# Kernel optimization log

Hardware: AMD Instinct MI355X
Metric: run time of the kernel (lower is better)

## Reference

```python
"""Hybrid autoregressive decoder trunk: DEPTH pre-norm residual layers. Each layer has a
parallel gated token-mixer block (dilated sliding-window attention | RWKV-7 time mixing |
S5 complex-diagonal SSM + GLU) fed by one combined input projection. The branches are
projected to D_MODEL, merged by per-channel sigmoid gates and passed through one output
projection. A SwiGLU FFN follows, and a final RMSNorm closes the trunk. All mixers are causal.

Inputs: x (BATCH, SEQ, D_MODEL) float32; per-layer parameters stacked on a leading DEPTH axis.
Output: (BATCH, SEQ, D_MODEL).
"""
import math
import jax
import jax.numpy as jnp
from jax import lax

D_MODEL = 1024
BATCH = 8
SEQ = 4096
DEPTH = 2

HEAD_DIM = 64
ATTN_WIDTH = 3 * D_MODEL // 8
ATTN_HEADS = ATTN_WIDTH // HEAD_DIM
ATTN_GROUPS = ((128, 1), (512, 4), (2048, 16))
ATTN_HEADS_PER_GROUP = ATTN_HEADS // len(ATTN_GROUPS)
RWKV_WIDTH = 3 * D_MODEL // 8
RWKV_HEADS = RWKV_WIDTH // HEAD_DIM
DECAY_LORA = 64
AAA_LORA = 64
GATE_LORA = 128
RWKV_IN = 3 * RWKV_WIDTH + DECAY_LORA + AAA_LORA + GATE_LORA
RWKV_SPLITS = (RWKV_WIDTH, 2 * RWKV_WIDTH, 3 * RWKV_WIDTH,
               3 * RWKV_WIDTH + DECAY_LORA, 3 * RWKV_WIDTH + DECAY_LORA + AAA_LORA)
GN_EPS = 64e-5
SSM_WIDTH = D_MODEL // 4
SSM_GROUP_CH = 16
SSM_GROUPS = SSM_WIDTH // SSM_GROUP_CH
SSM_STATE = 64
STEP_MIN = 1e-3
STEP_MAX = 1e-1
N_BRANCH = 3
ATTN_IN = 3 * ATTN_WIDTH
RWKV_OFF = ATTN_IN
SSM_OFF = RWKV_OFF + RWKV_IN
GATE_OFF = SSM_OFF + SSM_WIDTH
N_IN = GATE_OFF + N_BRANCH * D_MODEL
FFN_HIDDEN = ((8 * D_MODEL + 3 * 256 - 1) // (3 * 256)) * 256
NORM_EPS = 1e-6


def rmsnorm(z, gain):
    zf = z.astype(jnp.float32)
    y = zf * lax.rsqrt(jnp.mean(zf * zf, axis=-1, keepdims=True) + NORM_EPS) * gain.astype(jnp.float32)
    return y.astype(z.dtype)


def token_shift(z):
    return jnp.pad(z, ((0, 0), (1, 0), (0, 0)))[:, :-1]


def dilated_window_attention(q, k, v, window, dilation):
    """Causal dilated window: query t attends t - j*dilation, j = 0..window//dilation.
    q, k, v: (B, S, H, E). Returns output (B, S, H, E) and log softmax denominator (B, S, H)."""
    bsz, s, h, e = q.shape
    n_back = window // dilation
    span = n_back * dilation
    s_pad = -(-s // span) * span
    nb = s_pad // span

    def blocks(z):
        z = jnp.pad(z, ((0, 0), (0, s_pad - s), (0, 0), (0, 0)))
        return z.reshape(bsz, nb, n_back, dilation, h, e)

    def with_prev(z):
        prev = jnp.pad(z, ((0, 0), (1, 0), (0, 0), (0, 0), (0, 0), (0, 0)))[:, :-1]
        return jnp.concatenate([prev, z], axis=2)

    qb = blocks(q).astype(jnp.float32)
    kb = with_prev(blocks(k)).astype(jnp.float32)
    vb = with_prev(blocks(v)).astype(jnp.float32)
    scores = jnp.einsum('bnqrhe,bnkrhe->bnrhqk', qb, kb) * (e ** -0.5)
    qi = jnp.arange(n_back)[:, None]
    kj = jnp.arange(2 * n_back)[None, :]
    band = (kj >= qi) & (kj <= qi + n_back)
    has_prev = (jnp.arange(nb) > 0)[:, None, None] | (jnp.arange(2 * n_back) >= n_back)[None, None, :]
    mask = band[None] & has_prev
    scores = jnp.where(mask[None, :, None, None], scores, -jnp.inf)
    mx = jnp.max(scores, axis=-1, keepdims=True)
    p = jnp.exp(scores - mx)
    den = jnp.sum(p, axis=-1, keepdims=True)
    out = jnp.einsum('bnrhqk,bnkrhe->bnqrhe', p / den, vb)
    lse = (mx + jnp.log(den))[..., 0]
    out = out.reshape(bsz, s_pad, h, e)[:, :s]
    lse = jnp.transpose(lse, (0, 1, 4, 2, 3)).reshape(bsz, s_pad, h)[:, :s]
    return out, lse


def dilated_mixture_attention(p_attn):
    """p_attn: (B, S, 3*ATTN_WIDTH) -> (B, S, ATTN_WIDTH). Group outputs weighted by
    their softmax denominators (normalised over groups per position and head slot)."""
    bsz, s, _ = p_attn.shape
    q, k, v = (t.reshape(bsz, s, ATTN_HEADS, HEAD_DIM) for t in jnp.split(p_attn, 3, axis=-1))
    outs, lses = [], []
    for g, (window, dilation) in enumerate(ATTN_GROUPS):
        hs = slice(g * ATTN_HEADS_PER_GROUP, (g + 1) * ATTN_HEADS_PER_GROUP)
        o, lse = dilated_window_attention(q[:, :, hs], k[:, :, hs], v[:, :, hs], window, dilation)
        outs.append(o)
        lses.append(lse)
    alpha = jax.nn.softmax(jnp.stack(lses, axis=0), axis=0)
    o = jnp.concatenate([o_g * alpha[g][..., None] for g, o_g in enumerate(outs)], axis=2)
    return o.reshape(bsz, s, ATTN_WIDTH)


def wkv7_scan(r, w, k, v, a, b):
    """RWKV-7 state recurrence per head, S (value x key):
    S_t = S_{t-1} diag(w_t) + (S_{t-1} a_t) b_t^T + v_t k_t^T,  y_t = S_t r_t.
    All inputs (B, S, H, E) float32; returns (B, S, H, E)."""
    bsz, _, h, e = r.shape

    def step(state, inp):
        r_t, w_t, k_t, v_t, a_t, b_t = inp
        sa = jnp.einsum('bhij,bhj->bhi', state, a_t)
        state = (state * w_t[:, :, None, :] + sa[..., None] * b_t[:, :, None, :]
                 + v_t[..., None] * k_t[:, :, None, :])
        return state, jnp.einsum('bhij,bhj->bhi', state, r_t)

    xs = tuple(jnp.moveaxis(t, 1, 0) for t in (r, w, k, v, a, b))
    _, y = lax.scan(step, jnp.zeros((bsz, h, e, e), jnp.float32), xs)
    return jnp.moveaxis(y, 0, 1)


def rwkv7_time_mix(p_rwkv, shift_mix, w0, w2, a0, a2, g2, k_k, k_a, r_k, ln_w, ln_b):
    """p_rwkv: (B, S, RWKV_IN) = [r | k | v | decay-lora-down | iclr-lora-down | gate-lora-down].
    Returns (B, S, RWKV_WIDTH)."""
    bsz, s, _ = p_rwkv.shape
    z = p_rwkv.astype(jnp.float32)
    z = z + (token_shift(z) - z) * shift_mix
    r, k, v, xw, xa, xg = jnp.split(z, RWKV_SPLITS, axis=-1)
    w = -jax.nn.softplus(-(w0 + jnp.tanh(xw) @ w2)) - 0.5
    decay = jnp.exp(-jnp.exp(w))
    a = jax.nn.sigmoid(a0 + xa @ a2)
    g = jax.nn.sigmoid(xg) @ g2

    def heads(t):
        return t.reshape(bsz, s, RWKV_HEADS, HEAD_DIM)

    kk = heads(k * k_k)
    kk = kk / jnp.maximum(jnp.linalg.norm(kk, axis=-1, keepdims=True), 1e-12)
    k = k * (1.0 + (a - 1.0) * k_a)
    r_h, k_h, v_h, a_h = heads(r), heads(k), heads(v), heads(a)
    y = wkv7_scan(r_h, heads(decay), k_h, v_h, -kk, kk * a_h)
    mu = jnp.mean(y, axis=-1, keepdims=True)
    var = jnp.mean(jnp.square(y - mu), axis=-1, keepdims=True)
    y = ((y - mu) * lax.rsqrt(var + GN_EPS)).reshape(bsz, s, RWKV_WIDTH) * ln_w + ln_b
    bonus = jnp.sum(r_h * k_h * r_k, axis=-1, keepdims=True) * v_h
    return (y + bonus.reshape(bsz, s, RWKV_WIDTH)) * g


def _complex_linear_combine(e1, e2):
    a1r, a1i, b1r, b1i = e1
    a2r, a2i, b2r, b2i = e2
    return (a2r * a1r - a2i * a1i, a2r * a1i + a2i * a1r,
            a2r * b1r - a2i * b1i + b2r, a2r * b1i + a2i * b1r + b2i)


def s5_glu(p_ssm, a_re, a_im, log_step, b_re, b_im, c_re, c_im, d_skip, w_val, w_gate):
    """p_ssm: (B, S, SSM_WIDTH), channels in groups of 16; each group drives one 64-dim
    complex-diagonal state (MIMO). ZOH discretisation, associative scan, y = Re(C x) + D u,
    then GELU and GLU. Returns (B, S, SSM_WIDTH)."""
    bsz, s, _ = p_ssm.shape
    u = p_ssm.astype(jnp.float32).reshape(bsz, s, SSM_GROUPS, SSM_GROUP_CH)
    lam_re = a_re.astype(jnp.float32)
    lam_im = a_im.astype(jnp.float32)
    step = jnp.exp(log_step.astype(jnp.float32))[:, None]
    mag = jnp.exp(lam_re * step)
    ang = lam_im * step
    abar_re, abar_im = mag * jnp.cos(ang), mag * jnp.sin(ang)
    inv = 1.0 / (lam_re * lam_re + lam_im * lam_im)
    f_re = ((abar_re - 1.0) * lam_re + abar_im * lam_im) * inv
    f_im = (abar_im * lam_re - (abar_re - 1.0) * lam_im) * inv
    bbar_re = f_re[..., None] * b_re - f_im[..., None] * b_im
    bbar_im = f_re[..., None] * b_im + f_im[..., None] * b_re
    bu_re = jnp.einsum('bsgc,gpc->bsgp', u, bbar_re)
    bu_im = jnp.einsum('bsgc,gpc->bsgp', u, bbar_im)
    shape = bu_re.shape
    _, _, x_re, x_im = lax.associative_scan(
        _complex_linear_combine,
        (jnp.broadcast_to(abar_re, shape), jnp.broadcast_to(abar_im, shape), bu_re, bu_im),
        axis=1)
    y = (jnp.einsum('bsgp,gcp->bsgc', x_re, c_re) - jnp.einsum('bsgp,gcp->bsgc', x_im, c_im)
         + d_skip.reshape(SSM_GROUPS, SSM_GROUP_CH) * u)
    zg = jax.nn.gelu(y.reshape(bsz, s, SSM_WIDTH))
    return (zg @ w_val) * jax.nn.sigmoid(zg @ w_gate)


def swiglu(u, w_gate_up, w_down):
    a, b = jnp.split(u @ w_gate_up, 2, axis=-1)
    return (jax.nn.silu(a) * b) @ w_down


def setup_inputs(seed: int = 0) -> dict:
    key = jax.random.key(seed)
    ks = iter(jax.random.split(key, 40))
    f32 = jnp.float32

    def nrm(shape, scale):
        return jax.random.normal(next(ks), shape, f32) * scale

    def uni(shape, lo, hi):
        return jax.random.uniform(next(ks), shape, f32, lo, hi)

    L, D = DEPTH, D_MODEL
    G, P, C = SSM_GROUPS, SSM_STATE, SSM_GROUP_CH
    return {
        "x": nrm((BATCH, SEQ, D), 1.0),
        "norm_mix": 1.0 + nrm((L, D), 0.02),
        "w_in": nrm((L, D, N_IN), D ** -0.5),
        "rwkv_shift_mix": uni((L, RWKV_IN), 0.0, 1.0),
        "rwkv_w0": uni((L, RWKV_WIDTH), -6.0, -1.0),
        "rwkv_w2": nrm((L, DECAY_LORA, RWKV_WIDTH), 0.1 * DECAY_LORA ** -0.5),
        "rwkv_a0": nrm((L, RWKV_WIDTH), 0.1),
        "rwkv_a2": nrm((L, AAA_LORA, RWKV_WIDTH), 0.5 * AAA_LORA ** -0.5),
        "rwkv_g2": nrm((L, GATE_LORA, RWKV_WIDTH), GATE_LORA ** -0.5),
        "rwkv_k_k": 0.85 + nrm((L, RWKV_WIDTH), 0.02),
        "rwkv_k_a": 1.0 + nrm((L, RWKV_WIDTH), 0.02),
        "rwkv_r_k": nrm((L, RWKV_HEADS, HEAD_DIM), 0.1),
        "rwkv_ln_w": 1.0 + nrm((L, RWKV_WIDTH), 0.02),
        "rwkv_ln_b": nrm((L, RWKV_WIDTH), 0.02),
        "ssm_a_re": -0.5 + nrm((L, G, P), 0.01),
        "ssm_a_im": jnp.pi * jnp.arange(P, dtype=f32) + nrm((L, G, P), 0.01),
        "ssm_log_step": uni((L, G), math.log(STEP_MIN), math.log(STEP_MAX)),
        "ssm_b_re": nrm((L, G, P, C), (2 * C) ** -0.5),
        "ssm_b_im": nrm((L, G, P, C), (2 * C) ** -0.5),
        "ssm_c_re": nrm((L, G, C, P), P ** -0.5),
        "ssm_c_im": nrm((L, G, C, P), P ** -0.5),
        "ssm_d": nrm((L, SSM_WIDTH), 1.0),
        "ssm_glu_val": nrm((L, SSM_WIDTH, SSM_WIDTH), SSM_WIDTH ** -0.5),
        "ssm_glu_gate": nrm((L, SSM_WIDTH, SSM_WIDTH), SSM_WIDTH ** -0.5),
        "w_branch_attn": nrm((L, ATTN_WIDTH, D), ATTN_WIDTH ** -0.5),
        "w_branch_rwkv": nrm((L, RWKV_WIDTH, D), RWKV_WIDTH ** -0.5),
        "w_branch_ssm": nrm((L, SSM_WIDTH, D), SSM_WIDTH ** -0.5),
        "w_out": nrm((L, D, D), D ** -0.5),
        "norm_ffn": 1.0 + nrm((L, D), 0.02),
        "ffn_w_gate_up": nrm((L, D, 2 * FFN_HIDDEN), D ** -0.5),
        "ffn_w_down": nrm((L, FFN_HIDDEN, D), FFN_HIDDEN ** -0.5),
        "norm_final": 1.0 + nrm((D,), 0.02),
    }


def reference(x, norm_mix, w_in, rwkv_shift_mix, rwkv_w0, rwkv_w2, rwkv_a0, rwkv_a2, rwkv_g2,
              rwkv_k_k, rwkv_k_a, rwkv_r_k, rwkv_ln_w, rwkv_ln_b, ssm_a_re, ssm_a_im, ssm_log_step,
              ssm_b_re, ssm_b_im, ssm_c_re, ssm_c_im, ssm_d, ssm_glu_val, ssm_glu_gate,
              w_branch_attn, w_branch_rwkv, w_branch_ssm, w_out, norm_ffn, ffn_w_gate_up,
              ffn_w_down, norm_final):
    h = x
    for l in range(DEPTH):
        u = rmsnorm(h, norm_mix[l])
        p = u @ w_in[l]
        bsz, s, _ = p.shape
        y_attn = dilated_mixture_attention(p[..., :ATTN_IN]) @ w_branch_attn[l]
        y_rwkv = rwkv7_time_mix(p[..., RWKV_OFF:SSM_OFF], rwkv_shift_mix[l], rwkv_w0[l], rwkv_w2[l],
                                rwkv_a0[l], rwkv_a2[l], rwkv_g2[l], rwkv_k_k[l], rwkv_k_a[l],
                                rwkv_r_k[l], rwkv_ln_w[l], rwkv_ln_b[l]) @ w_branch_rwkv[l]
        y_ssm = s5_glu(p[..., SSM_OFF:GATE_OFF], ssm_a_re[l], ssm_a_im[l], ssm_log_step[l],
                       ssm_b_re[l], ssm_b_im[l], ssm_c_re[l], ssm_c_im[l], ssm_d[l],
                       ssm_glu_val[l], ssm_glu_gate[l]) @ w_branch_ssm[l]
        gates = jax.nn.sigmoid(p[..., GATE_OFF:].astype(jnp.float32)).reshape(bsz, s, N_BRANCH, D_MODEL)
        merged = gates[:, :, 0] * y_attn + gates[:, :, 1] * y_rwkv + gates[:, :, 2] * y_ssm
        h = h + (merged @ w_out[l]).astype(h.dtype)
        u = rmsnorm(h, norm_ffn[l])
        h = h + swiglu(u, ffn_w_gate_up[l], ffn_w_down[l]).astype(h.dtype)
    return rmsnorm(h, norm_final)
```

## Files before the change

### kernel.hip

```cpp
#include <hip/hip_runtime.h>
#include <hip/hip_cooperative_groups.h>
#include <cstdio>
#include <cstdint>
namespace cg = cooperative_groups;
#ifndef ONE_LAUNCH
#define ONE_LAUNCH 1
#endif
namespace pg8 {
#define PG8_LAS __attribute__((address_space(3)))
typedef unsigned short bf16_t;
typedef short bf16x8 __attribute__((ext_vector_type(8)));
typedef float f32x4 __attribute__((ext_vector_type(4)));
typedef float f32x2 __attribute__((ext_vector_type(2)));
typedef unsigned u32x4 __attribute__((ext_vector_type(4)));
typedef unsigned u32x2 __attribute__((ext_vector_type(2)));
constexpr int BM = 256, BK = 64, HALF = 128, HTB = HALF * BK * 2  , STAGE_BYTES = 8 * HTB, NXCD = 8, WGM = 8;

__host__ __device__ __forceinline__ int lds_byte(int r, int c) { const int st = (r >> 4) * 2 + (c >> 5), rr = r & 15, cc = c & 31, ob = rr * 64 + cc * 2; return st * 1024 + (ob ^ (((ob >> 9) & 1) << 5)); }
__host__ __device__ __forceinline__ void stage_rc(int b, int& R, int& C) { const int st = b / 1024, sb = b % 1024, swz = sb ^ (((sb >> 9) & 1) << 5); R = (st >> 1) * 16 + swz / 64; C = (st & 1) * 32 + (swz % 64) / 2; }
__host__ __device__ __forceinline__ int perm32(int rho) { const int n = rho >> 4, i = rho & 15; return 8 * (i >> 2) + 4 * n + (i & 3); }

struct Unit { int pm, pn; };
constexpr size_t EP_XN = 68ull << 20, EP_PS = 132ull << 20, EP_GT = 308ull << 20, EP_SO = 404ull << 20, EP_BR = 421ull << 20;
struct Gemm { const bf16_t* A; const bf16_t* Bt; int N, K, lda; };

struct StaticOrder {
    static constexpr int nM = 128;
    int nN, G, c;
    __host__ __device__ void init(int N, int G_, int c_) { nN = N / BM; G = G_; c = c_; }
    __host__ __device__ bool next(int i, Unit& u) const {
        const int nwg = nM * nN;
        const long L = (long)i * G + c; if (L >= nwg) return false;
        int wgid = (int)L; { const int q = nwg / NXCD, r = nwg % NXCD, xcd = wgid % NXCD, off = wgid / NXCD; wgid = (xcd < r ? xcd * (q + 1) : r * (q + 1) + (xcd - r) * q) + off; }
        const int nig = WGM * nN, gid = wgid / nig, fm = gid * WGM, gsz = (nM - fm) < WGM ? (nM - fm) : WGM;
        u.pm = fm + ((wgid % nig) % gsz); u.pn = (wgid % nig) / gsz; return true;
    }
    __device__ __forceinline__ void a_ready(const Unit&) const {}
    __device__ __forceinline__ void done(const Unit&) const {}
};

__device__ __forceinline__ unsigned cvt_pk_bf16(float lo, float hi) { unsigned r; asm volatile("v_cvt_pk_bf16_f32 %0, %1, %2" : "=v"(r) : "v"(lo), "v"(hi)); return r; }
__device__ __forceinline__ float bf_lo(unsigned w) { return __uint_as_float(w << 16); }
__device__ __forceinline__ float bf_hi(unsigned w) { return __uint_as_float(w & 0xffff0000u); }
__device__ __forceinline__ float sigmoidf_(float x) { return __builtin_amdgcn_rcpf(1.0f + __expf(-x)); }


struct EpiAny;
__device__ __forceinline__ void epi_win(bf16_t* PS, unsigned char* GT, bf16_t* BRW, const f32x4 (&acc)[2][2][4][2], const Unit& u, int wr, int wc, int fr, int fq) {
        const int row0 = u.pm * BM + wr * 64 + fr;
        if (u.pn < 11) {
            const int col0 = u.pn * BM + wc * 32 + 8 * fq;
#pragma unroll
            for (int ai = 0; ai < 2; ++ai)
#pragma unroll
                for (int m = 0; m < 4; ++m) { bf16_t* rowp = PS + (size_t)(row0 + ai * HALF + m * 16) * 2816 + col0;
#pragma unroll
                    for (int bj = 0; bj < 2; ++bj) { const f32x4 v0 = acc[ai][bj][m][0], v1 = acc[ai][bj][m][1];
                        u32x4 w; w.x = cvt_pk_bf16(v0[0], v0[1]); w.y = cvt_pk_bf16(v0[2], v0[3]); w.z = cvt_pk_bf16(v1[0], v1[1]); w.w = cvt_pk_bf16(v1[2], v1[3]);
                        *(u32x4*)(rowp + bj * HALF) = w;
                        if (m == 3 && fr == 15) *(u32x4*)(BRW + (size_t)((row0 + ai * HALF + m * 16) >> 6) * 2816 + col0 + bj * HALF) = w; } }
        } else {
            const int col0 = (u.pn - 11) * BM + wc * 32 + 8 * fq;
#pragma unroll
            for (int ai = 0; ai < 2; ++ai)
#pragma unroll
                for (int m = 0; m < 4; ++m) { unsigned char* rowp = GT + (size_t)(row0 + ai * HALF + m * 16) * 3072 + col0;
#pragma unroll
                    for (int bj = 0; bj < 2; ++bj) { const f32x4 v0 = acc[ai][bj][m][0], v1 = acc[ai][bj][m][1];
                        unsigned q[8];
#pragma unroll
                        for (int k = 0; k < 4; ++k) { q[k] = (unsigned)(sigmoidf_(v0[k]) * 255.0f + 0.5f); q[4 + k] = (unsigned)(sigmoidf_(v1[k]) * 255.0f + 0.5f); }
                        u32x2 w; w.x = q[0] | (q[1] << 8) | (q[2] << 16) | (q[3] << 24); w.y = q[4] | (q[5] << 8) | (q[6] << 16) | (q[7] << 24);
                        *(u32x2*)(rowp + bj * HALF) = w; } }
        }
    }

__device__ __forceinline__ void epi_merge(bf16_t* MG, const unsigned char* GT, int gi, const f32x4 (&acc)[2][2][4][2], const Unit& u, int wr, int wc, int fr, int fq) {
        const int row0 = u.pm * BM + wr * 64 + fr, col0 = u.pn * BM + wc * 32 + 8 * fq;
#pragma unroll
        for (int ai = 0; ai < 2; ++ai)
#pragma unroll
            for (int m = 0; m < 4; ++m) { const size_t r = (size_t)(row0 + ai * HALF + m * 16);
#pragma unroll
                for (int bj = 0; bj < 2; ++bj) { const int c = col0 + bj * HALF;
                    const u32x2 gq = *(const u32x2*)(GT + r * 3072 + gi * 1024 + c);
                    float v[8];
#pragma unroll
                    for (int k = 0; k < 4; ++k) { v[k] = acc[ai][bj][m][0][k] * ((float)((gq.x >> (8 * k)) & 255u) * (1.0f / 255.0f)); v[4 + k] = acc[ai][bj][m][1][k] * ((float)((gq.y >> (8 * k)) & 255u) * (1.0f / 255.0f)); }
                    u32x4* dst = (u32x4*)(MG + r * 1024 + c);
                    if (gi > 0) { const u32x4 p = *dst;
                        v[0] += bf_lo(p.x); v[1] += bf_hi(p.x); v[2] += bf_lo(p.y); v[3] += bf_hi(p.y); v[4] += bf_lo(p.z); v[5] += bf_hi(p.z); v[6] += bf_lo(p.w); v[7] += bf_hi(p.w); }
                    u32x4 w; w.x = cvt_pk_bf16(v[0], v[1]); w.y = cvt_pk_bf16(v[2], v[3]); w.z = cvt_pk_bf16(v[4], v[5]); w.w = cvt_pk_bf16(v[6], v[7]);
                    *dst = w; } }
    }

__device__ __forceinline__ void epi_res(const float* base, float* out, const f32x4 (&acc)[2][2][4][2], const Unit& u, int wr, int wc, int fr, int fq) {
        const int row0 = u.pm * BM + wr * 64 + fr, col0 = u.pn * BM + wc * 32 + 4 * fq;
#pragma unroll
        for (int ai = 0; ai < 2; ++ai)
#pragma unroll
            for (int m = 0; m < 4; ++m) { const size_t off = (size_t)(row0 + ai * HALF + m * 16) * 1024 + col0;
#pragma unroll
                for (int bj = 0; bj < 2; ++bj)
#pragma unroll
                    for (int n = 0; n < 2; ++n) { const f32x4 b = *(const f32x4*)(base + off + bj * HALF + n * 16); *(f32x4*)(out + off + bj * HALF + n * 16) = b + acc[ai][bj][m][n]; } }
    }

template <int MODE> __device__ __forceinline__ void epi_pair(bf16_t* O, int ldo, const f32x4 (&acc)[2][2][4][2], const Unit& u, int wr, int wc, int fr, int fq) {
        const int row0 = u.pm * BM + wr * 64 + fr, col0 = u.pn * HALF + wc * 32 + 8 * fq;
#pragma unroll
        for (int ai = 0; ai < 2; ++ai)
#pragma unroll
            for (int m = 0; m < 4; ++m) { bf16_t* rowp = O + (size_t)(row0 + ai * HALF + m * 16) * ldo + col0;
                float v[8];
#pragma unroll
                for (int n = 0; n < 2; ++n)
#pragma unroll
                    for (int k = 0; k < 4; ++k) { const float a = acc[ai][0][m][n][k], b = acc[ai][1][m][n][k];
                        v[4 * n + k] = (MODE == 0) ? (a * sigmoidf_(a) * b) : (a * sigmoidf_(b)); }
                u32x4 w; w.x = cvt_pk_bf16(v[0], v[1]); w.y = cvt_pk_bf16(v[2], v[3]); w.z = cvt_pk_bf16(v[4], v[5]); w.w = cvt_pk_bf16(v[6], v[7]);
                *(u32x4*)rowp = w; }
    }


struct EpiAny {
    int kind;
    int gi; unsigned char* ws; const float* base; float* out;
    __device__ __forceinline__ bool perm() const { return kind != 2; }
    __device__ __forceinline__ void operator()(const f32x4 (&acc)[2][2][4][2], const Unit& u, int wr, int wc, int fr, int fq) const {
        if (kind == 0) epi_win((bf16_t*)(ws + EP_PS), ws + EP_GT, (bf16_t*)(ws + EP_BR), acc, u, wr, wc, fr, fq);
        else if (kind == 1) epi_merge((bf16_t*)(ws + EP_XN), ws + EP_GT, gi, acc, u, wr, wc, fr, fq);
        else if (kind == 2) epi_res(base, out, acc, u, wr, wc, fr, fq);
        else if (kind == 3) epi_pair<0>((bf16_t*)(ws + EP_PS), 2816, acc, u, wr, wc, fr, fq);
        else epi_pair<1>((bf16_t*)(ws + EP_SO), 256, acc, u, wr, wc, fr, fq);
    }
};

template <class Epi, class Sched, bool ALIGN_EPI = false>
__device__ __forceinline__ void gemm_phase(PG8_LAS unsigned char* lds, const Gemm g, const Sched& S, const Epi& E) {
    int tid_ = threadIdx.x; asm volatile("" : "+v"(tid_));
    const int tid = tid_, wid = __builtin_amdgcn_readfirstlane(tid >> 6), lane = tid & 63, wr = wid >> 2, wc = wid & 3, fr = lane & 15, fq = lane >> 4;
    const int K = g.K, lda = g.lda, nt = K / BK;
    unsigned voffA[2], voffB[2];
#pragma unroll
    for (int i = 0; i < 2; ++i) { int R, C; stage_rc(tid * 16 + i * 8192, R, C); const int Rb = E.perm() ? ((R & ~31) + perm32(R & 31)) : R;
        voffA[i] = (unsigned)(R * lda + C) * 2u; voffB[i] = (unsigned)(Rb * K + C) * 2u; }
    const size_t kstep = (size_t)(BK * 2);
    const size_t hstepA = (size_t)HALF * lda * 2, hstepB = (size_t)HALF * K * 2;
    const size_t tstepA = 2 * hstepA, tstepB = 2 * hstepB;
    const unsigned ldsw = (unsigned)wid * 1024u;
    const int aoff = lds_byte(wr * 64 + fr, fq * 8), boff = lds_byte(wc * 32 + fr, fq * 8);
#define PG8_SA(b, h) (((b) * 2 + (h)) * HTB)
#define PG8_SB(b, h) ((4 + (b) * 2 + (h)) * HTB)
#define PG8_STAGE(bufoff, gbase, voff) do { _Pragma("unroll") for (int _i = 0; _i < 2; ++_i) \
        __builtin_amdgcn_global_load_lds((const unsigned*)((const char*)(gbase) + (voff)[_i]), (PG8_LAS unsigned*)(lds + (bufoff) + ldsw + _i * 8192), 16, 0, 0); } while (0)
#define PG8_LDA(dst, b, h) do { _Pragma("unroll") for (int m = 0; m < 4; ++m) _Pragma("unroll") for (int k = 0; k < 2; ++k) dst[m][k] = *(const PG8_LAS bf16x8*)(lds + PG8_SA(b, h) + aoff + m * 2048 + k * 1024); } while (0)
#define PG8_LDB(dst, b, h) do { _Pragma("unroll") for (int n = 0; n < 2; ++n) _Pragma("unroll") for (int k = 0; k < 2; ++k) dst[n][k] = *(const PG8_LAS bf16x8*)(lds + PG8_SB(b, h) + boff + n * 2048 + k * 1024); } while (0)
#define PG8_MMA(ai, bj, At, Bt) do { __builtin_amdgcn_s_setprio(1); _Pragma("unroll") for (int m = 0; m < 4; ++m) _Pragma("unroll") for (int n = 0; n < 2; ++n) _Pragma("unroll") for (int k = 0; k < 2; ++k) \
        acc[ai][bj][m][n] = __builtin_amdgcn_mfma_f32_16x16x32_bf16(Bt[n][k], At[m][k], acc[ai][bj][m][n], 0, 0, 0); __builtin_amdgcn_s_setprio(0); } while (0)
#define PG8_WAIT_V(n) asm volatile("s_waitcnt vmcnt(" #n ")" ::: "memory")
#define PG8_WAIT_L(n) asm volatile("s_waitcnt lgkmcnt(" #n ")" ::: "memory")
#define PG8_BAR __builtin_amdgcn_s_barrier()
#define PG8_SCHED __builtin_amdgcn_sched_barrier(0)
    Unit cur, nxt; int ui = 0;
    if (!S.next(0, cur)) return;
    f32x4 acc[2][2][4][2];
#pragma unroll
    for (int a = 0; a < 2; ++a)
#pragma unroll
        for (int b = 0; b < 2; ++b)
#pragma unroll
            for (int m = 0; m < 4; ++m)
#pragma unroll
                for (int n = 0; n < 2; ++n) acc[a][b][m][n] = (f32x4){0.f, 0.f, 0.f, 0.f};
    bf16x8 At[4][2], B0[2][2], B1[2][2];
    const char* cA = (const char*)g.A + (size_t)cur.pm * tstepA; const char* cB = (const char*)g.Bt + (size_t)cur.pn * tstepB;
    S.a_ready(cur);
    PG8_STAGE(PG8_SB(0, 0), cB, voffB); PG8_STAGE(PG8_SB(0, 1), cB + hstepB, voffB); PG8_STAGE(PG8_SA(0, 0), cA, voffA); PG8_STAGE(PG8_SA(0, 1), cA + hstepA, voffA);
    if (wr == 1) PG8_BAR;
    PG8_WAIT_V(2); PG8_BAR;
    PG8_STAGE(PG8_SB(1, 0), cB + kstep, voffB); PG8_STAGE(PG8_SA(1, 0), cA + kstep, voffA); PG8_STAGE(PG8_SB(1, 1), cB + hstepB + kstep, voffB);
    PG8_WAIT_V(6); PG8_BAR;
    for (;;) {
        const bool has_next = S.next(ui + 1, nxt);
        const char* nA = has_next ? (const char*)g.A + (size_t)nxt.pm * tstepA : cA; const char* nB = has_next ? (const char*)g.Bt + (size_t)nxt.pn * tstepB : cB;
        for (int t = 0; t < nt; t += 2) {
            const bool last = (t == nt - 2);
            const char* a1 = cA + (size_t)(t + 1) * kstep;
            const char* a2 = last ? nA : cA + (size_t)(t + 2) * kstep; const char* b2 = last ? nB : cB + (size_t)(t + 2) * kstep;
            const char* a3 = a2 + kstep; const char* b3 = b2 + kstep;
            if (last && has_next) S.a_ready(nxt);
            PG8_LDB(B0, 0, 0); PG8_LDB(B1, 0, 1); PG8_SCHED; PG8_LDA(At, 0, 0); PG8_STAGE(PG8_SA(1, 1), a1 + hstepA, voffA);
            PG8_WAIT_V(8); PG8_WAIT_L(0); PG8_BAR; PG8_MMA(0, 0, At, B0); PG8_MMA(0, 1, At, B1); PG8_BAR; PG8_SCHED;
            PG8_LDA(At, 0, 1); PG8_STAGE(PG8_SB(0, 0), b2, voffB); PG8_STAGE(PG8_SB(0, 1), b2 + hstepB, voffB); PG8_STAGE(PG8_SA(0, 0), a2, voffA);
            PG8_WAIT_V(8); PG8_WAIT_L(0); PG8_BAR; PG8_MMA(1, 0, At, B0); PG8_MMA(1, 1, At, B1); PG8_BAR; PG8_SCHED;
            PG8_LDB(B0, 1, 0); PG8_LDB(B1, 1, 1); PG8_SCHED; PG8_LDA(At, 1, 0); PG8_STAGE(PG8_SA(0, 1), a2 + hstepA, voffA);
            PG8_WAIT_V(8); PG8_WAIT_L(0); PG8_BAR; PG8_MMA(0, 0, At, B0); PG8_MMA(0, 1, At, B1); PG8_BAR; PG8_SCHED;
            PG8_LDA(At, 1, 1); PG8_STAGE(PG8_SB(1, 0), b3, voffB); PG8_STAGE(PG8_SB(1, 1), b3 + hstepB, voffB); PG8_STAGE(PG8_SA(1, 0), a3, voffA);
            PG8_WAIT_V(8); PG8_WAIT_L(0); PG8_BAR; PG8_MMA(1, 0, At, B0); PG8_MMA(1, 1, At, B1); PG8_BAR; PG8_SCHED;
        }
        if constexpr (ALIGN_EPI) { if (wr == 0) PG8_BAR; }
        E(acc, cur, wr, wc, fr, fq); S.done(cur);
        if (!has_next) break;
#pragma unroll
        for (int a = 0; a < 2; ++a)
#pragma unroll
            for (int b = 0; b < 2; ++b)
#pragma unroll
                for (int m = 0; m < 4; ++m)
#pragma unroll
                    for (int n = 0; n < 2; ++n) acc[a][b][m][n] = (f32x4){0.f, 0.f, 0.f, 0.f};
        cur = nxt; cA = nA; cB = nB; ++ui;
        if constexpr (ALIGN_EPI) { if (wr == 1) PG8_BAR; }
    }
    PG8_WAIT_V(0);
    if constexpr (!ALIGN_EPI) { if (wr == 0) PG8_BAR; }
    PG8_BAR;
#undef PG8_SA
#undef PG8_SB
#undef PG8_STAGE
#undef PG8_LDA
#undef PG8_LDB
#undef PG8_MMA
#undef PG8_WAIT_V
#undef PG8_WAIT_L
#undef PG8_BAR
#undef PG8_SCHED
}
}
constexpr int NWAVES = 8, NTHREADS = 512;
constexpr int BATCH = 8, SEQ = 4096, T = BATCH * SEQ, D = 1024, DEPTH = 2;
constexpr int NIN = 5888, PSW = 2816, NGATE = 3072, FFH = 2816;
constexpr int C_Q = 0, C_K = 384, C_V = 768, C_RW = 1152, C_LORA = 2304, C_SSM = 2560;
constexpr float NORM_EPS = 1e-6f, GN_EPS = 64e-5f;

constexpr size_t MiB = 1u << 20;
constexpr size_t WS_CTL = 0, CTL_ZERO_BYTES = 1 * MiB;
constexpr size_t WS_W = 1 * MiB, W_LAYER = 33 * MiB;
constexpr size_t WO_IN = 0, WO_BA = 12 * MiB, WO_BR = WO_BA + 768 * 1024, WO_BS = WO_BR + 768 * 1024, WO_OUT = 14 * MiB, WO_GU = 16 * MiB, WO_DN = 27 * MiB, WO_GLU = 32 * MiB + 512 * 1024,
                 WO_W2 = WO_GLU + 256 * 1024, WO_A2 = WO_W2 + 48 * 1024, WO_G2 = WO_A2 + 48 * 1024;
constexpr size_t WS_XN = 68 * MiB;
constexpr size_t WS_PS = 132 * MiB;
constexpr size_t WS_GT = 308 * MiB;
constexpr size_t WS_SO = 404 * MiB;
constexpr size_t WS_LSE = 420 * MiB;
constexpr size_t WS_SCR = 421 * MiB;
constexpr size_t WS_BR = WS_SCR;
constexpr size_t WS_RMC = WS_SCR + 3 * MiB;
constexpr size_t WS_RNT = WS_RMC + 24 * MiB;
constexpr size_t WS_REM = WS_RNT + 24 * MiB;
constexpr size_t WS_RGL = WS_REM + 24 * MiB;
static_assert(WS_RGL + 1 * MiB <= 512 * MiB, "scratch map");
constexpr size_t WS_END = 512 * MiB;

constexpr int LDS_BYTES = 147456;
constexpr int MISC_OFF = LDS_BYTES - 128;
constexpr int CW_BAR = 4096;

#define GAS __attribute__((address_space(1)))
#define LAS __attribute__((address_space(3)))
typedef unsigned short bf16;
typedef unsigned v4u __attribute__((ext_vector_type(4)));
typedef unsigned v2u __attribute__((ext_vector_type(2)));
typedef float f32x4 __attribute__((ext_vector_type(4)));
#define LDS_WAIT() asm volatile("s_waitcnt lgkmcnt(0)" ::: "memory")
#define VM_WAIT() asm volatile("s_waitcnt vmcnt(0)" ::: "memory")
__device__ __forceinline__ unsigned f2bf(float f) { unsigned u = __builtin_bit_cast(unsigned, f); return (u + 0x7fffu + ((u >> 16) & 1u)) >> 16; }
__device__ __forceinline__ unsigned pk2(float lo, float hi) { return f2bf(lo) | (f2bf(hi) << 16); }
__device__ __forceinline__ float bf2f(bf16 b) { return __uint_as_float((unsigned)b << 16); }
__device__ __forceinline__ float bflo(unsigned w) { return __uint_as_float(w << 16); }
__device__ __forceinline__ float bfhi(unsigned w) { return __uint_as_float(w & 0xffff0000u); }
template <int M> __device__ __forceinline__ float shx(float v) { static_assert(M < 32, "shx: xor mask inside a 32-lane half"); return __int_as_float(__builtin_amdgcn_ds_swizzle(__float_as_int(v), (M << 10) | 0x1f)); }
__device__ __forceinline__ float xsum32(float v) { auto r = __builtin_amdgcn_permlane32_swap(__float_as_uint(v), __float_as_uint(v), false, false); return __uint_as_float(r[0]) + __uint_as_float(r[1]); }
__device__ __forceinline__ float xmax32(float v) { auto r = __builtin_amdgcn_permlane32_swap(__float_as_uint(v), __float_as_uint(v), false, false); return fmaxf(__uint_as_float(r[0]), __uint_as_float(r[1])); }
__device__ __forceinline__ float wave_sum(float v) { v += shx<1>(v); v += shx<2>(v); v += shx<4>(v); v += shx<8>(v); v += shx<16>(v); return xsum32(v); }
__device__ __forceinline__ float sigm(float x) { return 1.0f / (1.0f + __expf(-x)); }

struct Args { const float* in[32]; float* out; unsigned char* ws; int ph_lo, ph_hi; };

typedef __attribute__((address_space(4))) const unsigned char* kptr_t;
struct KA {
    kptr_t p;
    typedef const float* cfptr_t; typedef float* fptr_t; typedef unsigned char* ucptr_t;
    __device__ __forceinline__ const float* in(int i) const { return *(const __attribute__((address_space(4))) cfptr_t*)(p + 8 * i); }
    __device__ __forceinline__ float* out() const { return *(const __attribute__((address_space(4))) fptr_t*)(p + 256); }
    __device__ __forceinline__ unsigned char* ws() const { return *(const __attribute__((address_space(4))) ucptr_t*)(p + 264); }
};
static_assert(sizeof(Args) == 280, "Args layout");

#ifndef DRY_SEL
#define DRY_SEL 0
#endif
struct Ctx {
    unsigned char* lds; unsigned char* ws; float* out;
    int tid, lane, wave, G, bid;
    int dry;
};

__device__ __forceinline__ void tr_item(const float* W, int ldw, int K, int nblk, bf16* WT, int goff, float* scr, int item, int lane) {
    const int kb = item / nblk, nb = item % nblk, k0 = 64 * kb, n0 = 32 * nb;
#pragma unroll 8
    for (int i = 0; i < 32; ++i) { const int kk = 2 * i + (lane >> 5); scr[kk * 33 + (lane & 31)] = W[(size_t)(k0 + kk) * ldw + n0 + (lane & 31)]; }
    LDS_WAIT(); asm volatile("" ::: "memory");
    const int c = lane & 7;
#pragma unroll
    for (int j = 0; j < 4; ++j) { const int n = (lane >> 3) + 8 * j; const float* s = scr + (8 * c) * 33 + n;
        v4u o; o.x = pk2(s[0 * 33], s[1 * 33]); o.y = pk2(s[2 * 33], s[3 * 33]); o.z = pk2(s[4 * 33], s[5 * 33]); o.w = pk2(s[6 * 33], s[7 * 33]);
        const int nn = n0 + n; const int drow = goff < 0 ? nn : ((nn >> 7) * 256 + goff + (nn & 127));
        *(v4u*)(WT + (size_t)drow * K + k0 + 8 * c) = o; }
    LDS_WAIT(); asm volatile("" ::: "memory");
}

__device__ __forceinline__ void phase_prep(const KA& A, const Ctx& F) {
    float* scr = (float*)(F.lds + F.wave * 16384);
    const int gw = F.bid * NWAVES + F.wave, NGW = F.G * NWAVES;
    constexpr int NM = 13;
    constexpr int cnt[NM] = {16 * 184, 6 * 32, 6 * 32, 4 * 32, 16 * 32, 16 * 88, 16 * 88, 44 * 32, 4 * 8, 4 * 8, 12, 12, 24};
    constexpr int per_layer = cnt[0] + cnt[1] + cnt[2] + cnt[3] + cnt[4] + cnt[5] + cnt[6] + cnt[7] + cnt[8] + cnt[9] + cnt[10] + cnt[11] + cnt[12];
    for (int it = gw; it < DEPTH * per_layer; it += NGW) {
        const int l = it / per_layer; int r = it % per_layer;
        unsigned char* wl = F.ws + WS_W + (size_t)l * W_LAYER;
        if (r < cnt[0]) { tr_item(A.in(2) + (size_t)l * D * NIN, NIN, D, NIN / 32, (bf16*)(wl + WO_IN), -1, scr, r, F.lane); continue; } r -= cnt[0];
        if (r < cnt[1]) { tr_item(A.in(24) + (size_t)l * 384 * D, D, 384, D / 32, (bf16*)(wl + WO_BA), -1, scr, r, F.lane); continue; } r -= cnt[1];
        if (r < cnt[2]) { tr_item(A.in(25) + (size_t)l * 384 * D, D, 384, D / 32, (bf16*)(wl + WO_BR), -1, scr, r, F.lane); continue; } r -= cnt[2];
        if (r < cnt[3]) { tr_item(A.in(26) + (size_t)l * 256 * D, D, 256, D / 32, (bf16*)(wl + WO_BS), -1, scr, r, F.lane); continue; } r -= cnt[3];
        if (r < cnt[4]) { tr_item(A.in(27) + (size_t)l * D * D, D, D, D / 32, (bf16*)(wl + WO_OUT), -1, scr, r, F.lane); continue; } r -= cnt[4];
        if (r < cnt[5]) { tr_item(A.in(29) + (size_t)l * D * 2 * FFH, 2 * FFH, D, FFH / 32, (bf16*)(wl + WO_GU), 0, scr, r, F.lane); continue; } r -= cnt[5];
        if (r < cnt[6]) { tr_item(A.in(29) + (size_t)l * D * 2 * FFH + FFH, 2 * FFH, D, FFH / 32, (bf16*)(wl + WO_GU), 128, scr, r, F.lane); continue; } r -= cnt[6];
        if (r < cnt[7]) { tr_item(A.in(30) + (size_t)l * FFH * D, D, FFH, D / 32, (bf16*)(wl + WO_DN), -1, scr, r, F.lane); continue; } r -= cnt[7];
        if (r < cnt[8]) { tr_item(A.in(22) + (size_t)l * 256 * 256, 256, 256, 8, (bf16*)(wl + WO_GLU), 0, scr, r, F.lane); continue; } r -= cnt[8];
        if (r < cnt[9]) { tr_item(A.in(23) + (size_t)l * 256 * 256, 256, 256, 8, (bf16*)(wl + WO_GLU), 128, scr, r, F.lane); continue; } r -= cnt[9];
        if (r < cnt[10]) { tr_item(A.in(5) + (size_t)l * 64 * 384, 384, 64, 12, (bf16*)(wl + WO_W2), -1, scr, r, F.lane); continue; } r -= cnt[10];
        if (r < cnt[11]) { tr_item(A.in(7) + (size_t)l * 64 * 384, 384, 64, 12, (bf16*)(wl + WO_A2), -1, scr, r, F.lane); continue; } r -= cnt[11];
        tr_item(A.in(8) + (size_t)l * 128 * 384, 384, 128, 12, (bf16*)(wl + WO_G2), -1, scr, r, F.lane);
    }
}

template <bool OUT_F32> __device__ __forceinline__ void phase_rmsnorm(const KA& A, const Ctx& F, const float* src, const float* gain, void* dst) {
    const int gw = F.bid * NWAVES + F.wave, NGW = F.G * NWAVES;
    f32x4 gv[4];
#pragma unroll
    for (int j = 0; j < 4; ++j) gv[j] = *((const f32x4*)gain + F.lane + 64 * j);
    for (int m = gw; m < T; m += NGW) {
        const f32x4* xr = (const f32x4*)(src + (size_t)m * D) + F.lane;
        f32x4 v[4]; float s = 0.f;
#pragma unroll
        for (int j = 0; j < 4; ++j) { v[j] = xr[64 * j]; s += (v[j].x * v[j].x + v[j].y * v[j].y) + (v[j].z * v[j].z + v[j].w * v[j].w); }
        const float rs = 1.0f / sqrtf(wave_sum(s) * (1.0f / D) + NORM_EPS);
        if (OUT_F32) {
            f32x4* o = (f32x4*)((float*)dst + (size_t)m * D) + F.lane;
#pragma unroll
            for (int j = 0; j < 4; ++j) o[64 * j] = v[j] * rs * gv[j];
        } else {
            v2u* o = (v2u*)((bf16*)dst + (size_t)m * D) + F.lane;
#pragma unroll
            for (int j = 0; j < 4; ++j) { const f32x4 y = v[j] * rs * gv[j]; v2u w; w.x = pk2(y.x, y.y); w.y = pk2(y.z, y.w); o[64 * j] = w; }
        }
    }
}
__device__ __forceinline__ void attn_v1(const KA& A, const Ctx& F, int blk, int nblk) {
    bf16* PS = (bf16*)(F.ws + WS_PS); float* LSE = (float*)(F.ws + WS_LSE);
#pragma unroll 1
    for (int item = blk * NTHREADS + F.tid; item < T * 12; item += nblk * NTHREADS) {
        const int hf = item & 1, it2 = item >> 1;
        const int h = it2 / T, bt = it2 % T, t = bt % SEQ;
        const int g = h >> 1, dil = (g == 0) ? 1 : (g == 1 ? 4 : 16);
        unsigned qp_[16]; float o[32];
        { const v4u* qp = (const v4u*)(PS + (size_t)bt * PSW + C_Q + h * 64 + hf * 32);
#pragma unroll
          for (int c = 0; c < 4; ++c) { const v4u w = qp[c]; qp_[4 * c + 0] = w.x; qp_[4 * c + 1] = w.y; qp_[4 * c + 2] = w.z; qp_[4 * c + 3] = w.w; } }
#pragma unroll
        for (int c = 0; c < 32; ++c) o[c] = 0.f;
        float mx = -1e30f, l = 0.f;
#pragma unroll 1
        for (int j = 0; j <= 128; ++j) {
            const int tk = t - j * dil; if (tk < 0) break;
            const size_t rowk = (size_t)(bt - j * dil) * PSW;
            const v4u* kp = (const v4u*)(PS + rowk + C_K + h * 64 + hf * 32); const v4u* vp = (const v4u*)(PS + rowk + C_V + h * 64 + hf * 32);
            float s = 0.f;
#pragma unroll
            for (int c = 0; c < 4; ++c) { const v4u w = kp[c];
                s += bflo(qp_[4 * c + 0]) * bflo(w.x) + bfhi(qp_[4 * c + 0]) * bfhi(w.x) + bflo(qp_[4 * c + 1]) * bflo(w.y) + bfhi(qp_[4 * c + 1]) * bfhi(w.y)
                   + bflo(qp_[4 * c + 2]) * bflo(w.z) + bfhi(qp_[4 * c + 2]) * bfhi(w.z) + bflo(qp_[4 * c + 3]) * bflo(w.w) + bfhi(qp_[4 * c + 3]) * bfhi(w.w); }
            s += shx<1>(s);
            s *= 0.125f;
            const float mn = fmaxf(mx, s), cf = __expf(mx - mn), p = __expf(s - mn);
            l = l * cf + p; mx = mn;
#pragma unroll
            for (int c = 0; c < 4; ++c) { const v4u w = vp[c];
                o[8 * c + 0] = o[8 * c + 0] * cf + p * bflo(w.x); o[8 * c + 1] = o[8 * c + 1] * cf + p * bfhi(w.x); o[8 * c + 2] = o[8 * c + 2] * cf + p * bflo(w.y); o[8 * c + 3] = o[8 * c + 3] * cf + p * bfhi(w.y);
                o[8 * c + 4] = o[8 * c + 4] * cf + p * bflo(w.z); o[8 * c + 5] = o[8 * c + 5] * cf + p * bfhi(w.z); o[8 * c + 6] = o[8 * c + 6] * cf + p * bflo(w.w); o[8 * c + 7] = o[8 * c + 7] * cf + p * bfhi(w.w); }
        }
        const float il = 1.0f / l;
        v4u* op = (v4u*)(PS + (size_t)bt * PSW + C_Q + h * 64 + hf * 32);
#pragma unroll
        for (int c = 0; c < 4; ++c) { v4u w; w.x = pk2(o[8 * c + 0] * il, o[8 * c + 1] * il); w.y = pk2(o[8 * c + 2] * il, o[8 * c + 3] * il); w.z = pk2(o[8 * c + 4] * il, o[8 * c + 5] * il); w.w = pk2(o[8 * c + 6] * il, o[8 * c + 7] * il); op[c] = w; }
        if (hf == 0) LSE[(size_t)bt * 6 + h] = mx + __logf(l);
    }
}
__device__ __forceinline__ void attn_finalize(const KA& A, const Ctx& F) {
    bf16* PS = (bf16*)(F.ws + WS_PS); const float* LSE = (const float*)(F.ws + WS_LSE);
    for (int item = F.bid * NTHREADS + F.tid; item < T * 48; item += F.G * NTHREADS) {
        const int bt = item / 48, r = item % 48, h = r >> 3, c = r & 7, j = h & 1;
        const float l0 = LSE[(size_t)bt * 6 + j], l1 = LSE[(size_t)bt * 6 + 2 + j], l2 = LSE[(size_t)bt * 6 + 4 + j], lm = LSE[(size_t)bt * 6 + h];
        const float mx = fmaxf(l0, fmaxf(l1, l2));
        const float al = __expf(lm - mx) / (__expf(l0 - mx) + __expf(l1 - mx) + __expf(l2 - mx));
        v4u* p = (v4u*)(PS + (size_t)bt * PSW + C_Q + h * 64) + c; v4u w = *p;
        w.x = pk2(bflo(w.x) * al, bfhi(w.x) * al); w.y = pk2(bflo(w.y) * al, bfhi(w.y) * al); w.z = pk2(bflo(w.z) * al, bfhi(w.z) * al); w.w = pk2(bflo(w.w) * al, bfhi(w.w) * al);
        if (!(F.dry && (DRY_SEL & 4))) *p = w;
    }
}

__device__ __forceinline__ void rwkv_v1(const KA& A, const Ctx& F, int l, int b, int h) {
    constexpr int CH = 32;
    bf16* PS = (bf16*)(F.ws + WS_PS);
    float* L = (float*)F.lds;
    float* ZR = L, *ZK = L + CH * 64, *ZV = L + 2 * CH * 64, *ZX = L + 3 * CH * 64;
    float* WD = ZX + CH * 256, *KA = WD + CH * 64, *KB = KA + CH * 64, *GG = KB + CH * 64, *YB = GG + CH * 64, *BON = YB + CH * 64, *PREV = BON + 64;
    const float* mix = A.in(3) + (size_t)l * 1408;
    const float* w0 = A.in(4) + l * 384, *w2 = A.in(5) + (size_t)l * 64 * 384, *a0 = A.in(6) + l * 384, *a2 = A.in(7) + (size_t)l * 64 * 384, *g2 = A.in(8) + (size_t)l * 128 * 384;
    const float* k_k = A.in(9) + l * 384, *k_a = A.in(10) + l * 384, *r_k = A.in(11) + l * 384, *ln_w = A.in(12) + l * 384, *ln_b = A.in(13) + l * 384;
    const int tid = F.tid, lane = F.lane;
    const int hc = h * 64 + lane;
    float S[8];
#pragma unroll
    for (int j = 0; j < 8; ++j) S[j] = 0.f;
    const int si = tid >> 3, sj = (tid & 7) * 8;
#pragma unroll 1
    for (int ch = 0; ch < SEQ / CH; ++ch) {
        const int t0 = ch * CH; const size_t row0 = (size_t)b * SEQ + t0;
        float* PRc = PREV + (ch & 1) * 192, *PRn = PREV + ((ch + 1) & 1) * 192;
#pragma unroll 1
        for (int e = tid; e < CH * 192; e += NTHREADS) {
            const int t = e / 192, c3 = e % 192, which = c3 >> 6, c = c3 & 63;
            const int col = C_RW + which * 384 + h * 64 + c;
            const float cur = bf2f(PS[(row0 + t) * PSW + col]);
            float prev;
            if (t == 0) prev = (ch == 0) ? 0.f : PRc[c3]; else prev = bf2f(PS[(row0 + t - 1) * PSW + col]);
            if (t == CH - 1) PRn[c3] = cur;
            const float z = cur + (prev - cur) * mix[which * 384 + h * 64 + c];
            L[which * CH * 64 + t * 64 + c] = z;
        }
#pragma unroll 1
        for (int e = tid; e < CH * 256; e += NTHREADS) {
            const int t = e >> 8, j = e & 255; const int col = C_LORA + j;
            const float cur = bf2f(PS[(row0 + t) * PSW + col]);
            const float prev = (t0 + t == 0) ? 0.f : bf2f(PS[(row0 + t - 1) * PSW + col]);
            float z = cur + (prev - cur) * mix[1152 + j];
            if (j < 64) z = tanhf(z); else if (j >= 128) z = sigm(z);
            ZX[t * 256 + j] = z;
        }
        __syncthreads();
        {
            float accw[4], acca[4], accg[4];
#pragma unroll
            for (int i = 0; i < 4; ++i) { accw[i] = 0.f; acca[i] = 0.f; accg[i] = 0.f; }
#pragma unroll 2
            for (int j = 0; j < 64; ++j) { const float ww = w2[j * 384 + hc], aa = a2[j * 384 + hc];
#pragma unroll
                for (int i = 0; i < 4; ++i) { const int t = F.wave + 8 * i; accw[i] += ZX[t * 256 + j] * ww; acca[i] += ZX[t * 256 + 64 + j] * aa; } }
#pragma unroll 2
            for (int j = 0; j < 128; ++j) { const float gg = g2[j * 384 + hc];
#pragma unroll
                for (int i = 0; i < 4; ++i) { const int t = F.wave + 8 * i; accg[i] += ZX[t * 256 + 128 + j] * gg; } }
            const float w0c = w0[hc], a0c = a0[hc], kkc = k_k[hc], kac = k_a[hc], rkc = r_k[hc];
#pragma unroll
            for (int i = 0; i < 4; ++i) { const int t = F.wave + 8 * i; const int o = t * 64 + lane;
                const float x = -(w0c + accw[i]); const float sp = (x > 20.f) ? x : log1pf(__expf(x)); const float w = -sp - 0.5f;
                const float av = sigm(a0c + acca[i]);
                const float kraw = ZK[o]; float kk = kraw * kkc; const float nrm = sqrtf(wave_sum(kk * kk)); kk = kk / fmaxf(nrm, 1e-12f);
                const float knew = kraw * (1.0f + (av - 1.0f) * kac);
                const float bon = wave_sum(ZR[o] * knew * rkc);
                ZK[o] = knew; WD[o] = __expf(-__expf(w)); KA[o] = -kk; KB[o] = kk * av; GG[o] = accg[i]; if (lane == 0) BON[t] = bon; }
        }
        __syncthreads();
#pragma unroll 2
        for (int t = 0; t < CH; ++t) {
            const f32x4 a0v = *(const f32x4*)(KA + t * 64 + sj), a1v = *(const f32x4*)(KA + t * 64 + sj + 4);
            const f32x4 w0v = *(const f32x4*)(WD + t * 64 + sj), w1v = *(const f32x4*)(WD + t * 64 + sj + 4);
            const f32x4 b0v = *(const f32x4*)(KB + t * 64 + sj), b1v = *(const f32x4*)(KB + t * 64 + sj + 4);
            const f32x4 k0v = *(const f32x4*)(ZK + t * 64 + sj), k1v = *(const f32x4*)(ZK + t * 64 + sj + 4);
            const f32x4 r0v = *(const f32x4*)(ZR + t * 64 + sj), r1v = *(const f32x4*)(ZR + t * 64 + sj + 4);
            const float vi = ZV[t * 64 + si];
            float sa = 0.f;
#pragma unroll
            for (int j = 0; j < 4; ++j) sa += S[j] * a0v[j] + S[4 + j] * a1v[j];
            sa += shx<1>(sa); sa += shx<2>(sa); sa += shx<4>(sa);
            float y = 0.f;
#pragma unroll
            for (int j = 0; j < 4; ++j) { S[j] = S[j] * w0v[j] + sa * b0v[j] + vi * k0v[j]; S[4 + j] = S[4 + j] * w1v[j] + sa * b1v[j] + vi * k1v[j]; y += S[j] * r0v[j] + S[4 + j] * r1v[j]; }
            y += shx<1>(y); y += shx<2>(y); y += shx<4>(y);
            if ((tid & 7) == 0) YB[t * 64 + si] = y;
        }
        __syncthreads();
        const float lw = ln_w[hc], lb = ln_b[hc];
#pragma unroll
        for (int i = 0; i < 4; ++i) { const int t = F.wave + 8 * i; const int o = t * 64 + lane;
            const float y = YB[o]; const float mu = wave_sum(y) * (1.0f / 64.0f); const float dv = y - mu; const float var = wave_sum(dv * dv) * (1.0f / 64.0f);
            const float yn = dv * (1.0f / sqrtf(var + GN_EPS)) * lw + lb;
            const float out = (yn + BON[t] * ZV[o]) * GG[o];
            PS[(row0 + t) * PSW + C_RW + h * 64 + lane] = (bf16)f2bf(out); }
        __syncthreads();
    }
}

__device__ __forceinline__ float gelu_tanh(float x) { const float u = 0.7978845608028654f * (x + 0.044715f * x * x * x); const float th = 1.0f - 2.0f / (__expf(2.0f * u) + 1.0f); return 0.5f * x * (1.0f + th); }
__device__ __forceinline__ void ssm_v1(const KA& A, const Ctx& F, int l, int b, int g) {
    bf16* PS = (bf16*)(F.ws + WS_PS);
    float* L = (float*)F.lds;
    float* U = L, *XR = L + 1024, *XI = L + 1024 + 64 * 65, *CR = L + 1024 + 2 * 64 * 65, *CI = CR + 1024;
    const int tid = F.tid, lane = F.lane, p = lane;
    float are, aim, bre[16], bim[16];
    {
        const float step = __expf(A.in(16)[l * 16 + g]);
        const float lr = A.in(14)[(size_t)l * 1024 + g * 64 + p], li = A.in(15)[(size_t)l * 1024 + g * 64 + p];
        const float mag = __expf(lr * step), ang = li * step; float sn, cs; sincosf(ang, &sn, &cs);
        are = mag * cs; aim = mag * sn;
        const float inv = 1.0f / (lr * lr + li * li);
        const float fre = ((are - 1.0f) * lr + aim * li) * inv, fim = (aim * lr - (are - 1.0f) * li) * inv;
        const float* br = A.in(17) + (size_t)l * 16384 + (size_t)(g * 64 + p) * 16, *bi = A.in(18) + (size_t)l * 16384 + (size_t)(g * 64 + p) * 16;
#pragma unroll
        for (int c = 0; c < 16; ++c) { bre[c] = fre * br[c] - fim * bi[c]; bim[c] = fre * bi[c] + fim * br[c]; }
    }
    for (int e = tid; e < 1024; e += NTHREADS) { CR[e] = A.in(19)[(size_t)l * 16384 + g * 1024 + e]; CI[e] = A.in(20)[(size_t)l * 16384 + g * 1024 + e]; }
    const float* dsk = A.in(21) + l * 256 + g * 16;
    float xr = 0.f, xi = 0.f;
#pragma unroll 1
    for (int ch = 0; ch < SEQ / 64; ++ch) {
        const size_t row0 = (size_t)b * SEQ + ch * 64;
        for (int e = tid; e < 1024; e += NTHREADS) { const int t = e >> 4, c = e & 15; U[e] = bf2f(PS[(row0 + t) * PSW + C_SSM + g * 16 + c]); }
        __syncthreads();
#pragma unroll
        for (int i = 0; i < 8; ++i) { const int t = F.wave + 8 * i; float sr = 0.f, sii = 0.f;
#pragma unroll
            for (int c = 0; c < 16; ++c) { const float u = U[t * 16 + c]; sr += bre[c] * u; sii += bim[c] * u; }
            XR[t * 65 + p] = sr; XI[t * 65 + p] = sii; }
        __syncthreads();
        if (F.wave == 0) {
#pragma unroll 4
            for (int t = 0; t < 64; ++t) { const float nr = are * xr - aim * xi + XR[t * 65 + p], ni = are * xi + aim * xr + XI[t * 65 + p]; xr = nr; xi = ni; XR[t * 65 + p] = xr; XI[t * 65 + p] = xi; }
        }
        __syncthreads();
        { const int t = tid >> 3, c2 = (tid & 7) * 2;
#pragma unroll
          for (int q = 0; q < 2; ++q) { const int c = c2 + q; float y = 0.f;
#pragma unroll 4
              for (int pp = 0; pp < 64; ++pp) y += CR[c * 64 + pp] * XR[t * 65 + pp] - CI[c * 64 + pp] * XI[t * 65 + pp];
              y += dsk[c] * U[t * 16 + c];
              PS[(row0 + t) * PSW + C_SSM + g * 16 + c] = (bf16)f2bf(gelu_tanh(y)); } }
        __syncthreads();
    }
}
typedef short bf16x8_t __attribute__((ext_vector_type(8)));
typedef float f32x16 __attribute__((ext_vector_type(16)));
typedef short v4i16_t __attribute__((ext_vector_type(4)));
typedef __bf16 bf16x2_t __attribute__((ext_vector_type(2)));
typedef float f32x2_t __attribute__((ext_vector_type(2)));
__device__ __forceinline__ unsigned cvtpk(float lo, float hi) { f32x2_t v = {lo, hi}; bf16x2_t b = __builtin_convertvector(v, bf16x2_t); return __builtin_bit_cast(unsigned, b); }
__device__ __forceinline__ v4i16_t ds_tr16(const unsigned char* p) { return __builtin_amdgcn_ds_read_tr16_b64_v4i16((LAS v4i16_t*)p); }
__device__ __forceinline__ int crow16(int g, int hh) { return (g & 3) + 8 * (g >> 2) + 4 * hh; }

constexpr int ATT_VS = 96;
constexpr int ATT_ITEMS = BATCH * 6 * 16;

__device__ __forceinline__ void attn_v2(const KA& A, const Ctx& F, int blk, int nblk) {
    bf16* PS = (bf16*)(F.ws + WS_PS); float* LSE = (float*)(F.ws + WS_LSE);
    unsigned char* VI = F.lds;
    const int lane = F.lane, q = lane & 31, hh = lane >> 5, w = F.wave;
#pragma unroll 1
    for (int item = blk; item < ATT_ITEMS; item += nblk) {
        const int idx16 = item & 15, h = (item >> 4) % 6, b = item / 96;
        const int g = h >> 1, dsh = 2 * g, dil = 1 << dsh;
        const int bpr = 16 >> dsh, r = idx16 / bpr, i0 = (idx16 % bpr) * 256;
        const size_t tb = (size_t)b * SEQ + r;
#pragma unroll
        for (int ps = 0; ps < 6; ++ps) { const int row = (F.tid >> 3) + 64 * ps, ch = F.tid & 7; int ki = i0 - 128 + row; ki = ki < 0 ? 0 : ki;
            const v4u v = *(const v4u*)(PS + (tb + (size_t)ki * dil) * PSW + C_V + h * 64 + ch * 8);
            *(v4u*)(VI + (row * ATT_VS + ch * 8) * 2) = v; }
        bf16x8_t qf[4];
        { const bf16* qp = PS + (tb + (size_t)(i0 + 32 * w + q) * dil) * PSW + C_Q + h * 64 + 8 * hh;
#pragma unroll
          for (int s = 0; s < 4; ++s) qf[s] = *(const bf16x8_t*)(qp + 16 * s); }
        f32x16 p[5];
#pragma unroll
        for (int kt = 0; kt < 5; ++kt) {
            int ki = i0 + 32 * w - 128 + 32 * kt + q; ki = ki < 0 ? 0 : ki;
            const bf16* kp = PS + (tb + (size_t)ki * dil) * PSW + C_K + h * 64 + 8 * hh;
            bf16x8_t kf[4];
#pragma unroll
            for (int s = 0; s < 4; ++s) kf[s] = *(const bf16x8_t*)(kp + 16 * s);
            f32x16 acc = {};
#pragma unroll
            for (int s = 0; s < 4; ++s) acc = __builtin_amdgcn_mfma_f32_32x32x16_bf16(kf[s], qf[s], acc, 0, 0, 0);
            p[kt] = acc;
        }
        const int kbase = i0 + 32 * w - 128;
        float mx = -3.0e38f;
#pragma unroll
        for (int kt = 0; kt < 5; ++kt)
#pragma unroll
            for (int gq = 0; gq < 16; ++gq) { const int kl = crow16(gq, hh); const int dist = q + 128 - 32 * kt - kl;
                const bool ok = (dist >= 0) && (dist <= 128) && (kbase + 32 * kt + kl >= 0);
                const float s = ok ? p[kt][gq] : -3.0e38f; p[kt][gq] = s; mx = fmaxf(mx, s); }
        mx = xmax32(mx);
        const float sc = 0.125f * 1.4426950408889634f;
        float l = 0.f;
#pragma unroll
        for (int kt = 0; kt < 5; ++kt)
#pragma unroll
            for (int gq = 0; gq < 16; ++gq) { const float e = __builtin_amdgcn_exp2f((p[kt][gq] - mx) * sc); p[kt][gq] = e; l += e; }
        l = xsum32(l);
        __syncthreads();
        f32x16 o[2]; o[0] = f32x16{}; o[1] = f32x16{};
        const unsigned char* vb = VI + ((32 * w + 4 * hh + ((lane & 15) >> 2)) * ATT_VS + 16 * ((lane >> 4) & 1) + 4 * (lane & 3)) * 2;
#pragma unroll
        for (int kt = 0; kt < 5; ++kt)
#pragma unroll
            for (int s = 0; s < 2; ++s) {
                v4u pw; pw.x = cvtpk(p[kt][8 * s + 0], p[kt][8 * s + 1]); pw.y = cvtpk(p[kt][8 * s + 2], p[kt][8 * s + 3]); pw.z = cvtpk(p[kt][8 * s + 4], p[kt][8 * s + 5]); pw.w = cvtpk(p[kt][8 * s + 6], p[kt][8 * s + 7]);
                const bf16x8_t pb = __builtin_bit_cast(bf16x8_t, pw);
#pragma unroll
                for (int dt = 0; dt < 2; ++dt) {
                    const unsigned char* vp = vb + ((32 * kt + 16 * s) * ATT_VS + 32 * dt) * 2;
                    const v4i16_t lo = ds_tr16(vp), hi = ds_tr16(vp + 8 * ATT_VS * 2);
                    const bf16x8_t va = (bf16x8_t){lo[0], lo[1], lo[2], lo[3], hi[0], hi[1], hi[2], hi[3]};
                    o[dt] = __builtin_amdgcn_mfma_f32_32x32x16_bf16(va, pb, o[dt], 0, 0, 0);
                }
            }
        const float il = 1.0f / l;
        bf16* op = PS + (tb + (size_t)(i0 + 32 * w + q) * dil) * PSW + C_Q + h * 64 + 4 * hh;
#pragma unroll
        for (int dt = 0; dt < 2; ++dt)
#pragma unroll
            for (int g4 = 0; g4 < 4; ++g4) { v2u wv; wv.x = cvtpk(o[dt][4 * g4 + 0] * il, o[dt][4 * g4 + 1] * il); wv.y = cvtpk(o[dt][4 * g4 + 2] * il, o[dt][4 * g4 + 3] * il);
                if (!(F.dry && (DRY_SEL & 2))) *(v2u*)(op + 32 * dt + 8 * g4) = wv; }
        if (hh == 0 && !(F.dry && (DRY_SEL & 2))) LSE[(tb + (size_t)(i0 + 32 * w + q) * dil) * 6 + h] = mx * 0.125f + __logf(l);
        __syncthreads();
    }
}
constexpr int TS = 72;
constexpr int RL_A = 0, RL_B = 9216, RL_K = 18432, RL_R = 27648, RL_AT = 36864, RL_VT = 46080, RL_BHT = 55296, RL_KHT = 64512,
              RL_AAK = 73728, RL_ARB = 82944, RL_ARK = 92160, RL_AABF = 101376, RL_TF = 117760, RL_PB = 134144;
constexpr int RL_TB = RL_A, RL_XT = RL_B, RL_WT = RL_K, RL_UT = RL_AAK;
constexpr int RL_WLF = 73728, RL_ALF = 90112, RL_GF = 106496, RL_LW = 122880;
static_assert(RL_LW + 16384 <= LDS_BYTES && RL_PB + 3072 <= LDS_BYTES, "rwkv LDS map");
constexpr int RW_ITEMS = BATCH * 6 * 64;
#ifndef SEC
#define SEC 0xFFFF
#endif

__device__ __forceinline__ bf16x8_t ldfrag(const unsigned char* tile, int row, int s, int hh) { return *(const bf16x8_t*)(tile + (row * TS + 16 * s + 8 * hh) * 2); }
__device__ __forceinline__ f32x16 mm64(f32x16 acc, const unsigned char* At, int arow0, const unsigned char* Bt, int brow0, int ks, int lane) {
    const int r = lane & 31, hh = lane >> 5;
#pragma unroll
    for (int s = 0; s < 4; ++s) if (s < ks) acc = __builtin_amdgcn_mfma_f32_32x32x16_bf16(ldfrag(At, arow0 + r, s, hh), ldfrag(Bt, brow0 + r, s, hh), acc, 0, 0, 0);
    return acc;
}
__device__ __forceinline__ void st_tileT(unsigned char* tile, int ncol, int m0, const f32x16& acc, int hh) {
#pragma unroll
    for (int g4 = 0; g4 < 4; ++g4) { v2u wv; wv.x = cvtpk(acc[4 * g4 + 0], acc[4 * g4 + 1]); wv.y = cvtpk(acc[4 * g4 + 2], acc[4 * g4 + 3]);
        *(v2u*)(tile + (ncol * TS + m0 + 8 * g4 + 4 * hh) * 2) = wv; }
}
__device__ __forceinline__ bf16x8_t pack8(const float (&z)[8]) { v4u pw; pw.x = cvtpk(z[0], z[1]); pw.y = cvtpk(z[2], z[3]); pw.z = cvtpk(z[4], z[5]); pw.w = cvtpk(z[6], z[7]); return __builtin_bit_cast(bf16x8_t, pw); }
__device__ __forceinline__ void unpack8(const v4u w, float (&z)[8]) { z[0] = bflo(w.x); z[1] = bfhi(w.x); z[2] = bflo(w.y); z[3] = bfhi(w.y); z[4] = bflo(w.z); z[5] = bfhi(w.z); z[6] = bflo(w.w); z[7] = bfhi(w.w); }

template <int ACT> __device__ __forceinline__ bf16x8_t lora_frag(const bf16* PS, size_t grow, bool first, int jcol, const float* mix) {
    float c[8], p[8];
    unpack8(*(const v4u*)(PS + grow * PSW + C_LORA + jcol), c);
    if (first) {
#pragma unroll
        for (int e = 0; e < 8; ++e) p[e] = 0.f;
    } else unpack8(*(const v4u*)(PS + (grow - 1) * PSW + C_LORA + jcol), p);
    const f32x4 m0 = *(const f32x4*)(mix + 1152 + jcol), m1 = *(const f32x4*)(mix + 1152 + jcol + 4);
    float z[8];
#pragma unroll
    for (int e = 0; e < 8; ++e) { const float mm = e < 4 ? m0[e] : m1[e - 4]; float v = c[e] + (p[e] - c[e]) * mm;
        if (ACT == 1) v = 1.0f - 2.0f / (__expf(2.0f * v) + 1.0f); else if (ACT == 2) v = sigm(v);
        z[e] = v; }
    return pack8(z);
}

__device__ __forceinline__ void rwkv_p1(const KA& A, const Ctx& F, int l) {
    bf16* PS = (bf16*)(F.ws + WS_PS); const bf16* BRB = (const bf16*)(F.ws + WS_BR);
    unsigned char* L = F.lds;
    unsigned char* wl = F.ws + WS_W + (size_t)l * W_LAYER;
    const bf16* W2T = (const bf16*)(wl + WO_W2); const bf16* A2T = (const bf16*)(wl + WO_A2); const bf16* G2T = (const bf16*)(wl + WO_G2);
    const float* mix = A.in(3) + (size_t)l * 1408;
    int tid = F.tid, lane = F.lane, r32 = lane & 31, hh = lane >> 5; const int w = F.wave;
#ifdef SECD
    const int sec_ = F.dry ? SECD : 0xFFFF;
#else
    constexpr int sec_ = 0xFFFF;
#endif
#define RW_FENCE() do { __syncthreads(); asm volatile("" : "+v"(tid)); lane = tid & 63; r32 = lane & 31; hh = lane >> 5; hc = h * 64 + lane; } while (0)
#pragma unroll 1
    for (int item = F.bid; item < RW_ITEMS; item += F.G) {
        const int j = item & 63, h = (item >> 6) % 6, b = item / 384;
        const size_t row0 = (size_t)b * SEQ + 64 * j;
        int hc = h * 64 + lane;
        if (sec_ & 1) {
            const int tl = (w & 3), ct = tl >> 1, tt = tl & 1;
            const size_t grow = row0 + 32 * tt + r32; const bool first = (j == 0) && (tt == 0) && (r32 == 0);
            if (w < 4) {
                f32x16 acc = {};
#pragma unroll
                for (int s = 0; s < 8; ++s) { const bf16x8_t af = *(const bf16x8_t*)(G2T + (size_t)(h * 64 + 32 * ct + r32) * 128 + 16 * s + 8 * hh);
                    acc = __builtin_amdgcn_mfma_f32_32x32x16_bf16(af, lora_frag<2>(PS, grow, first, 128 + 16 * s + 8 * hh, mix), acc, 0, 0, 0); }
                float* G = (float*)(L + RL_GF);
#pragma unroll
                for (int g4 = 0; g4 < 4; ++g4) *(f32x4*)(G + (32 * tt + r32) * 64 + 32 * ct + 8 * g4 + 4 * hh) = (f32x4){acc[4 * g4], acc[4 * g4 + 1], acc[4 * g4 + 2], acc[4 * g4 + 3]};
            } else {
                f32x16 accw = {}, acca = {};
#pragma unroll
                for (int s = 0; s < 4; ++s) {
                    const bf16x8_t wf = *(const bf16x8_t*)(W2T + (size_t)(h * 64 + 32 * ct + r32) * 64 + 16 * s + 8 * hh);
                    const bf16x8_t af = *(const bf16x8_t*)(A2T + (size_t)(h * 64 + 32 * ct + r32) * 64 + 16 * s + 8 * hh);
                    accw = __builtin_amdgcn_mfma_f32_32x32x16_bf16(wf, lora_frag<1>(PS, grow, first, 16 * s + 8 * hh, mix), accw, 0, 0, 0);
                    acca = __builtin_amdgcn_mfma_f32_32x32x16_bf16(af, lora_frag<0>(PS, grow, first, 64 + 16 * s + 8 * hh, mix), acca, 0, 0, 0); }
                float* WLp = (float*)(L + RL_WLF); float* ALp = (float*)(L + RL_ALF);
#pragma unroll
                for (int g4 = 0; g4 < 4; ++g4) { const int o = (32 * tt + r32) * 64 + 32 * ct + 8 * g4 + 4 * hh;
                    *(f32x4*)(WLp + o) = (f32x4){accw[4 * g4], accw[4 * g4 + 1], accw[4 * g4 + 2], accw[4 * g4 + 3]};
                    *(f32x4*)(ALp + o) = (f32x4){acca[4 * g4], acca[4 * g4 + 1], acca[4 * g4 + 2], acca[4 * g4 + 3]}; }
            }
        }
        float rr[8], kn[8], vv[8], kk[8], bb[8], eadd[8];
        {
            const float mr = mix[hc], mk = mix[384 + hc], mv = mix[768 + hc];
#pragma unroll
            for (int i = 0; i < 8; ++i) { const int t = w + 8 * i; const size_t g = row0 + t;
                const bf16* cp = PS + g * PSW + C_RW + hc;
                const float cr = bf2f(cp[0]), ck = bf2f(cp[384]), cv = bf2f(cp[768]);
                float pr, pk, pv;
                if (t == 0) { if (j == 0) { pr = 0.f; pk = 0.f; pv = 0.f; } else { const bf16* bp = BRB + (size_t)(b * 64 + j - 1) * PSW + C_RW + hc; pr = bf2f(bp[0]); pk = bf2f(bp[384]); pv = bf2f(bp[768]); } }
                else { const bf16* pp = cp - PSW; pr = bf2f(pp[0]); pk = bf2f(pp[384]); pv = bf2f(pp[768]); }
                rr[i] = cr + (pr - cr) * mr; kn[i] = ck + (pk - ck) * mk; vv[i] = cv + (pv - cv) * mv; }
        }
        RW_FENCE();
        if (sec_ & 2) {
            const float* WLp = (const float*)(L + RL_WLF); const float* ALp = (const float*)(L + RL_ALF); const float* G = (const float*)(L + RL_GF); float* LW = (float*)(L + RL_LW);
            const float w0c = A.in(4)[l * 384 + hc], a0c = A.in(6)[l * 384 + hc], kkc = A.in(9)[l * 384 + hc], kac = A.in(10)[l * 384 + hc], rkc = A.in(11)[l * 384 + hc];
            const float lnw = A.in(12)[l * 384 + hc], lnb = A.in(13)[l * 384 + hc];
            bf16* EM = (bf16*)(F.ws + WS_REM) + (size_t)item * 4096;
#pragma unroll
            for (int i = 0; i < 8; ++i) { const int t = w + 8 * i; const int o = t * 64 + lane;
                const float x = -(w0c + WLp[o]); const float sp = (x > 20.f) ? x : __logf(1.0f + __expf(x)); const float wv = -sp - 0.5f;
                LW[o] = -__expf(wv);
                const float av = sigm(a0c + ALp[o]); const float gv = G[o];
                float kq = kn[i] * kkc; const float nrm = sqrtf(wave_sum(kq * kq)); kq = kq / fmaxf(nrm, 1e-12f);
                const float knew = kn[i] * (1.0f + (av - 1.0f) * kac);
                const float bon = wave_sum(rr[i] * knew * rkc);
                kk[i] = kq; bb[i] = kq * av; kn[i] = knew;
                if (!(F.dry && (DRY_SEL & 1))) EM[o] = (bf16)f2bf(lnw * gv); eadd[i] = (lnb + bon * vv[i]) * gv; }
        }
        RW_FENCE();
        if ((sec_ & 4) && w == 0) { float* LW = (float*)(L + RL_LW); float c[64];
#pragma unroll
            for (int t = 0; t < 64; ++t) c[t] = LW[t * 64 + lane];
#pragma unroll
            for (int t = 1; t < 64; ++t) c[t] += c[t - 1];
#pragma unroll
            for (int t = 0; t < 64; ++t) LW[t * 64 + lane] = c[t];
            if (!(F.dry && (DRY_SEL & 1))) ((float*)(F.ws + WS_RGL))[(size_t)item * 64 + lane] = __expf(c[63]); }
        RW_FENCE();
        if (sec_ & 8) {
            const float* CU = (const float*)(L + RL_LW); const float cl = CU[63 * 64 + lane];
            bf16* At = (bf16*)(L + RL_A), *Bt = (bf16*)(L + RL_B), *Kt = (bf16*)(L + RL_K), *Rt = (bf16*)(L + RL_R);
            bf16* ATt = (bf16*)(L + RL_AT), *VTt = (bf16*)(L + RL_VT), *BHt = (bf16*)(L + RL_BHT), *KHt = (bf16*)(L + RL_KHT);
#pragma unroll
            for (int i = 0; i < 8; ++i) { const int t = w + 8 * i;
                const float ct = CU[t * 64 + lane], cp = (t == 0) ? 0.f : CU[(t - 1) * 64 + lane];
                const float ep = __expf(cp), et = __expf(ct), ei = __expf(-ct), eh = __expf(cl - ct);
                const bf16 av = (bf16)f2bf(-kk[i] * ep);
                At[t * TS + lane] = av; ATt[lane * TS + t] = av;
                Rt[t * TS + lane] = (bf16)f2bf(rr[i] * et);
                Bt[t * TS + lane] = (bf16)f2bf(bb[i] * ei); Kt[t * TS + lane] = (bf16)f2bf(kn[i] * ei);
                VTt[lane * TS + t] = (bf16)f2bf(vv[i]); BHt[lane * TS + t] = (bf16)f2bf(bb[i] * eh); KHt[lane * TS + t] = (bf16)f2bf(kn[i] * eh); }
        }
        RW_FENCE();
#pragma unroll
        for (int rep = 0; rep < ((sec_ & 16) ? 2 : 0); ++rep) { const int job = w + 8 * rep, prod = job >> 2, tt = (job >> 1) & 1, st = job & 1;
            f32x16 acc = {};
            acc = mm64(acc, L + ((prod & 1) ? RL_K : RL_B), 32 * st, L + ((prod & 2) ? RL_R : RL_A), 32 * tt, 4, lane);
            const int t = 32 * tt + r32; const int incl = prod >> 1;
#pragma unroll
            for (int g = 0; g < 16; ++g) { const int s = 32 * st + crow16(g, hh); if (!(s < t + incl)) acc[g] = 0.f; }
            if (prod == 0) { float* AF = (float*)(L + RL_AABF);
#pragma unroll
                for (int g4 = 0; g4 < 4; ++g4) *(f32x4*)(AF + t * 64 + 32 * st + 8 * g4 + 4 * hh) = (f32x4){acc[4 * g4], acc[4 * g4 + 1], acc[4 * g4 + 2], acc[4 * g4 + 3]};
            } else st_tileT(L + (prod == 1 ? RL_AAK : (prod == 2 ? RL_ARB : RL_ARK)), t, 32 * st, acc, hh);
        }
        RW_FENCE();
        if (sec_ & 32) {
            const float* AF = (const float*)(L + RL_AABF); float* TF = (float*)(L + RL_TF); float* PB = (float*)(L + RL_PB);
            if (w == 0) {
                const int I = lane >> 4, jc = lane & 15; float x[16];
#pragma unroll
                for (int r = 0; r < 16; ++r) { float s = (r == jc) ? 1.f : 0.f;
#pragma unroll
                    for (int q = 0; q < 16; ++q) if (q < r) s += AF[(16 * I + r) * 64 + 16 * I + q] * x[q];
                    x[r] = s; TF[(16 * I + r) * 64 + 16 * I + jc] = s; }
            } else if (w >= 4) { const int tl = w - 4, tt = tl >> 1, it = tl & 1;
                f32x16 acc = {};
                acc = mm64(acc, L + RL_AAK, 32 * tt, L + RL_VT, 32 * it, tt ? 4 : 2, lane);
                st_tileT(L + RL_XT, 32 * it + r32, 32 * tt, acc, hh); }
            RW_FENCE();
#pragma unroll 1
            for (int dist = 1; dist < 4; ++dist) { const int nb = 4 - dist;
                for (int o = tid; o < nb * 256; o += NTHREADS) { const int J = o >> 8, I = J + dist, rw = (o >> 4) & 15, cc = o & 15; float s = 0.f;
                    for (int Kb = J; Kb < I; ++Kb)
#pragma unroll
                        for (int m = 0; m < 16; ++m) s += AF[(16 * I + rw) * 64 + 16 * Kb + m] * TF[(16 * Kb + m) * 64 + 16 * J + cc];
                    PB[o] = s; }
                __syncthreads();
                for (int o = tid; o < nb * 256; o += NTHREADS) { const int J = o >> 8, I = J + dist, rw = (o >> 4) & 15, cc = o & 15; float s = 0.f;
#pragma unroll
                    for (int m = 0; m < 16; ++m) s += TF[(16 * I + rw) * 64 + 16 * I + m] * PB[(J << 8) + m * 16 + cc];
                    TF[(16 * I + rw) * 64 + 16 * J + cc] = s; }
                __syncthreads();
            }
            bf16* TB = (bf16*)(L + RL_TB);
#pragma unroll
            for (int e = 0; e < 8; ++e) { const int o = tid + NTHREADS * e, t = o >> 6, s = o & 63; TB[t * TS + s] = ((s >> 4) > (t >> 4)) ? (bf16)0 : (bf16)f2bf(TF[o]); }
        }
        RW_FENCE();
        if (sec_ & 64) { const int mat = w >> 2, tl = w & 3, tt = tl >> 1, nt = tl & 1;
          f32x16 acc = {};
          acc = mm64(acc, L + RL_TB, 32 * tt, L + (mat ? RL_XT : RL_AT), 32 * nt, tt ? 4 : 2, lane);
          st_tileT(L + (mat ? RL_UT : RL_WT), 32 * nt + r32, 32 * tt, acc, hh); }
        RW_FENCE();
        if (sec_ & 128) { const int tl = w & 3, ta = tl >> 1, tb2 = tl & 1;
          if (w < 4) {
              f32x16 acc = {};
              acc = mm64(acc, L + RL_WT, 32 * ta, L + RL_BHT, 32 * tb2, 4, lane);
              bf16* MC = (bf16*)(F.ws + WS_RMC) + (size_t)item * 4096;
#pragma unroll
              for (int g4 = 0; g4 < 4; ++g4) { v2u wv; wv.x = cvtpk(acc[4 * g4], acc[4 * g4 + 1]); wv.y = cvtpk(acc[4 * g4 + 2], acc[4 * g4 + 3]); if (!(F.dry && (DRY_SEL & 1))) *(v2u*)(MC + (32 * tb2 + r32) * 64 + 32 * ta + 8 * g4 + 4 * hh) = wv; }
              f32x16 an = {};
              an = mm64(an, L + RL_BHT, 32 * ta, L + RL_UT, 32 * tb2, 4, lane);
              an = mm64(an, L + RL_KHT, 32 * ta, L + RL_VT, 32 * tb2, 4, lane);
              bf16* NT = (bf16*)(F.ws + WS_RNT) + (size_t)item * 4096;
#pragma unroll
              for (int g4 = 0; g4 < 4; ++g4) { v2u wv; wv.x = cvtpk(an[4 * g4], an[4 * g4 + 1]); wv.y = cvtpk(an[4 * g4 + 2], an[4 * g4 + 3]); if (!(F.dry && (DRY_SEL & 1))) *(v2u*)(NT + (32 * tb2 + r32) * 64 + 32 * ta + 8 * g4 + 4 * hh) = wv; }
          } else {
              f32x16 acc = {};
              acc = mm64(acc, L + RL_WT, 32 * ta, L + RL_ARB, 32 * tb2, tb2 ? 4 : 2, lane);
              const int t = 32 * tb2 + r32; const bf16* Rt = (const bf16*)(L + RL_R);
              bf16* qd = PS + (row0 + t) * PSW + C_RW + h * 64;
#pragma unroll
              for (int g4 = 0; g4 < 4; ++g4) { const int c0 = 32 * ta + 8 * g4 + 4 * hh; const v2u rv = *(const v2u*)(Rt + t * TS + c0);
                  v2u wv; wv.x = cvtpk(acc[4 * g4] + bflo(rv.x), acc[4 * g4 + 1] + bfhi(rv.x)); wv.y = cvtpk(acc[4 * g4 + 2] + bflo(rv.y), acc[4 * g4 + 3] + bfhi(rv.y)); if (!(F.dry && (DRY_SEL & 1))) *(v2u*)(qd + c0) = wv; }
              f32x16 ay = {};
              ay = mm64(ay, L + RL_UT, 32 * ta, L + RL_ARB, 32 * tb2, tb2 ? 4 : 2, lane);
              ay = mm64(ay, L + RL_VT, 32 * ta, L + RL_ARK, 32 * tb2, tb2 ? 4 : 2, lane);
              bf16* yd = PS + (row0 + t) * PSW + C_RW + 384 + h * 64;
#pragma unroll
              for (int g4 = 0; g4 < 4; ++g4) { v2u wv; wv.x = cvtpk(ay[4 * g4], ay[4 * g4 + 1]); wv.y = cvtpk(ay[4 * g4 + 2], ay[4 * g4 + 3]); if (!(F.dry && (DRY_SEL & 1))) *(v2u*)(yd + 32 * ta + 8 * g4 + 4 * hh) = wv; }
          }
#pragma unroll
          for (int i = 0; i < 8; ++i) { const int t = w + 8 * i; if (!(F.dry && (DRY_SEL & 1))) PS[(row0 + t) * PSW + C_RW + 768 + hc] = (bf16)f2bf(eadd[i]); }
        }
        RW_FENCE();
    }
}
#undef RW_FENCE

constexpr int RW_PF = 4;
constexpr size_t WS_RHS = WS_XN;
struct ScanOps { bf16x8_t mf[4]; f32x4 gl[4]; v2u nv[4]; };
__device__ __forceinline__ void scan_load(ScanOps& o, const unsigned char* ws, int item, int ta, int tb2, int r32, int hh) {
    const bf16* MC = (const bf16*)(ws + WS_RMC) + (size_t)item * 4096; const bf16* NT = (const bf16*)(ws + WS_RNT) + (size_t)item * 4096; const float* GL = (const float*)(ws + WS_RGL) + (size_t)item * 64;
#pragma unroll
    for (int s = 0; s < 4; ++s) o.mf[s] = *(const bf16x8_t*)(MC + (32 * ta + r32) * 64 + 16 * s + 8 * hh);
#pragma unroll
    for (int g4 = 0; g4 < 4; ++g4) { const int c0 = 32 * ta + 8 * g4 + 4 * hh; o.gl[g4] = *(const f32x4*)(GL + c0); o.nv[g4] = *(const v2u*)(NT + (32 * tb2 + r32) * 64 + c0); }
}
__device__ __forceinline__ void rwkv_scan(const KA& A, const Ctx& F, int l, int b, int h) {
    unsigned char* L = F.lds;
    const int tid = F.tid, lane = F.lane, w = F.wave, r32 = lane & 31, hh = lane >> 5;
    for (int o = tid; o < 2 * 9216 / 4; o += NTHREADS) ((unsigned*)L)[o] = 0u;
    __syncthreads();
    const bool act = w < 4;
    const int ta = (w >> 1) & 1, tb2 = w & 1;
    const int item0 = (b * 6 + h) * 64;
    bf16* HS = (bf16*)(F.ws + WS_RHS) + (size_t)item0 * 4096;
    f32x16 Hacc = {};
    ScanOps ops[RW_PF];
#pragma unroll
    for (int p = 0; p < RW_PF; ++p) if (act) scan_load(ops[p], F.ws, item0 + p, ta, tb2, r32, hh);
#pragma unroll 1
    for (int j0 = 0; j0 < 64; j0 += RW_PF) {
#pragma unroll
        for (int p = 0; p < RW_PF; ++p) { const int j = j0 + p;
            const unsigned char* HBc = L + (p & 1) * 9216; unsigned char* HBn = L + ((p + 1) & 1) * 9216;
            if (act) {
            if (!(F.dry && (DRY_SEL & 2))) {
#pragma unroll
                for (int g4 = 0; g4 < 4; ++g4) { v2u wv; wv.x = cvtpk(Hacc[4 * g4], Hacc[4 * g4 + 1]); wv.y = cvtpk(Hacc[4 * g4 + 2], Hacc[4 * g4 + 3]); *(v2u*)(HS + (size_t)j * 4096 + (32 * tb2 + r32) * 64 + 32 * ta + 8 * g4 + 4 * hh) = wv; } }
            const ScanOps cur = ops[p];
            if (j + RW_PF < 64) scan_load(ops[p], F.ws, item0 + j + RW_PF, ta, tb2, r32, hh);
#pragma unroll
            for (int g4 = 0; g4 < 4; ++g4) { Hacc[4 * g4 + 0] = Hacc[4 * g4 + 0] * cur.gl[g4][0] + bflo(cur.nv[g4].x); Hacc[4 * g4 + 1] = Hacc[4 * g4 + 1] * cur.gl[g4][1] + bfhi(cur.nv[g4].x);
                Hacc[4 * g4 + 2] = Hacc[4 * g4 + 2] * cur.gl[g4][2] + bflo(cur.nv[g4].y); Hacc[4 * g4 + 3] = Hacc[4 * g4 + 3] * cur.gl[g4][3] + bfhi(cur.nv[g4].y); }
#pragma unroll
            for (int s = 0; s < 4; ++s) Hacc = __builtin_amdgcn_mfma_f32_32x32x16_bf16(cur.mf[s], ldfrag(HBc, 32 * tb2 + r32, s, hh), Hacc, 0, 0, 0);
            st_tileT(HBn, 32 * tb2 + r32, 32 * ta, Hacc, hh);
            }
            asm volatile("s_waitcnt lgkmcnt(0)" ::: "memory");
            __builtin_amdgcn_s_barrier();
            asm volatile("" ::: "memory");
        }
    }
}

__device__ __forceinline__ void rwkv_p3(const KA& A, const Ctx& F) {
    bf16* PS = (bf16*)(F.ws + WS_PS);
    const int lane = F.lane, w = F.wave, r32 = lane & 31, hh = lane >> 5, tb2 = w & 1;
#pragma unroll 1
    for (int it4 = F.bid; it4 < RW_ITEMS / 4; it4 += F.G) {
        const int item = it4 * 4 + (w >> 1); const int j = item & 63, h = (item >> 6) % 6, b = item / 384;
        const size_t row0 = (size_t)b * SEQ + 64 * j;
        const int t = 32 * tb2 + r32;
        const bf16* qd = PS + (row0 + t) * PSW + C_RW + h * 64; const bf16* yd = qd + 384; const bf16* ed = qd + 768; const bf16* EM = (const bf16*)(F.ws + WS_REM) + (size_t)item * 4096 + t * 64;
        const bf16* HS = (const bf16*)(F.ws + WS_RHS) + (size_t)item * 4096;
        bf16x8_t qf[4], hf[2][4];
#pragma unroll
        for (int s = 0; s < 4; ++s) { qf[s] = *(const bf16x8_t*)(qd + 16 * s + 8 * hh); hf[0][s] = *(const bf16x8_t*)(HS + r32 * 64 + 16 * s + 8 * hh); hf[1][s] = *(const bf16x8_t*)(HS + (32 + r32) * 64 + 16 * s + 8 * hh); }
        f32x16 y[2]; v2u em[2][4], ea[2][4];
#pragma unroll
        for (int it = 0; it < 2; ++it)
#pragma unroll
            for (int g4 = 0; g4 < 4; ++g4) { const int i0 = 32 * it + 8 * g4 + 4 * hh; const v2u yv = *(const v2u*)(yd + i0); em[it][g4] = *(const v2u*)(EM + i0); ea[it][g4] = *(const v2u*)(ed + i0);
                y[it][4 * g4] = bflo(yv.x); y[it][4 * g4 + 1] = bfhi(yv.x); y[it][4 * g4 + 2] = bflo(yv.y); y[it][4 * g4 + 3] = bfhi(yv.y); }
#pragma unroll
        for (int it = 0; it < 2; ++it)
#pragma unroll
            for (int s = 0; s < 4; ++s) y[it] = __builtin_amdgcn_mfma_f32_32x32x16_bf16(hf[it][s], qf[s], y[it], 0, 0, 0);
        float s1 = 0.f, s2 = 0.f;
#pragma unroll
        for (int it = 0; it < 2; ++it)
#pragma unroll
            for (int g = 0; g < 16; ++g) { s1 += y[it][g]; s2 += y[it][g] * y[it][g]; }
        s1 = xsum32(s1); s2 = xsum32(s2);
        const float mu = s1 * (1.0f / 64.0f); const float var = fmaxf(s2 * (1.0f / 64.0f) - mu * mu, 0.f); const float rs = 1.0f / sqrtf(var + GN_EPS);
        bf16* od = PS + (row0 + t) * PSW + C_RW + h * 64;
#pragma unroll
        for (int it = 0; it < 2; ++it)
#pragma unroll
            for (int g4 = 0; g4 < 4; ++g4) { const int i0 = 32 * it + 8 * g4 + 4 * hh; const v2u emv = em[it][g4], eav = ea[it][g4];
                v2u wv; wv.x = cvtpk((y[it][4 * g4] - mu) * rs * bflo(emv.x) + bflo(eav.x), (y[it][4 * g4 + 1] - mu) * rs * bfhi(emv.x) + bfhi(eav.x));
                wv.y = cvtpk((y[it][4 * g4 + 2] - mu) * rs * bflo(emv.y) + bflo(eav.y), (y[it][4 * g4 + 3] - mu) * rs * bfhi(emv.y) + bfhi(eav.y));
                if (!(F.dry && (DRY_SEL & 4))) *(v2u*)(od + i0) = wv; }
    }
}
constexpr size_t SSG_TM = 0, SSG_GM = 131072, SSG_HM = 196608, SSG_LAM = 262144, SSG_BYTES = 263168;
constexpr size_t WS_SSM = WS_RGL + 1 * MiB;
static_assert(WS_SSM + 32 * SSG_BYTES <= 512 * MiB, "ssm matrices fit the workspace");
constexpr int ZS = 132;

__device__ __forceinline__ void ssm_prep(const KA& A, const Ctx& F, int l, int g) {
    float* L = (float*)F.lds;
    float* PWr = L, *PWi = L + 17 * 64, *BBr = L + 2 * 17 * 64, *BBi = BBr + 1024, *CCr = BBi + 1024, *CCi = CCr + 1024, *KE = CCi + 1024;
    unsigned char* base = F.ws + WS_SSM + (size_t)(l * 16 + g) * SSG_BYTES;
    const int tid = F.tid;
    __syncthreads();
    if (tid < 64) { const int p = tid;
        const float step = __expf(A.in(16)[l * 16 + g]);
        const float lr = A.in(14)[(size_t)l * 1024 + g * 64 + p], li = A.in(15)[(size_t)l * 1024 + g * 64 + p];
        const float ang = li * step;
        for (int m = 0; m <= 16; ++m) { const float sn = __sinf(ang * (float)m), cs = __cosf(ang * (float)m); const float mg = __expf(lr * step * (float)m); PWr[m * 64 + p] = mg * cs; PWi[m * 64 + p] = mg * sn; }
        const float are = PWr[64 + p], aim = PWi[64 + p];
        const float inv = 1.0f / (lr * lr + li * li);
        const float fre = ((are - 1.0f) * lr + aim * li) * inv, fim = (aim * lr - (are - 1.0f) * li) * inv;
        const float* br = A.in(17) + (size_t)l * 16384 + (size_t)(g * 64 + p) * 16, *bi = A.in(18) + (size_t)l * 16384 + (size_t)(g * 64 + p) * 16;
        for (int c = 0; c < 16; ++c) { BBr[p * 16 + c] = fre * br[c] - fim * bi[c]; BBi[p * 16 + c] = fre * bi[c] + fim * br[c]; }
        float* lam = (float*)(base + SSG_LAM); lam[p] = PWr[16 * 64 + p]; lam[64 + p] = PWi[16 * 64 + p];
    }
    for (int e = tid; e < 1024; e += NTHREADS) { CCr[e] = A.in(19)[(size_t)l * 16384 + g * 1024 + e]; CCi[e] = A.in(20)[(size_t)l * 16384 + g * 1024 + e]; }
    __syncthreads();
    for (int e = tid; e < 4096; e += NTHREADS) { const int tau = e >> 8, c = (e >> 4) & 15, cp = e & 15; float s = 0.f;
        for (int p = 0; p < 64; ++p) { const float wr = CCr[c * 64 + p] * PWr[tau * 64 + p] - CCi[c * 64 + p] * PWi[tau * 64 + p], wi = CCr[c * 64 + p] * PWi[tau * 64 + p] + CCi[c * 64 + p] * PWr[tau * 64 + p];
            s += wr * BBr[p * 16 + cp] - wi * BBi[p * 16 + cp]; }
        KE[e] = s; }
    __syncthreads();
    const float* dsk = A.in(21) + l * 256 + g * 16;
    bf16* TM = (bf16*)(base + SSG_TM); bf16* GM = (bf16*)(base + SSG_GM); bf16* HM = (bf16*)(base + SSG_HM);
    for (int e = tid; e < 65536; e += NTHREADS) { const int n = e >> 8, k = e & 255, tp = n >> 4, c = n & 15, sp = k >> 4, cp = k & 15;
        float v = (sp <= tp) ? KE[((tp - sp) << 8) + (c << 4) + cp] : 0.f; if (sp == tp && c == cp) v += dsk[c];
        TM[e] = (bf16)f2bf(v); }
    for (int e = tid; e < 32768; e += NTHREADS) { const int n = e >> 8, k = e & 255, p = n & 63, im = n >> 6, sp = k >> 4, cp = k & 15, m = 15 - sp;
        const float wr = PWr[m * 64 + p] * BBr[p * 16 + cp] - PWi[m * 64 + p] * BBi[p * 16 + cp], wi = PWr[m * 64 + p] * BBi[p * 16 + cp] + PWi[m * 64 + p] * BBr[p * 16 + cp];
        GM[e] = (bf16)f2bf(im ? wi : wr); }
    for (int e = tid; e < 32768; e += NTHREADS) { const int n = e >> 7, k = e & 127, tp = n >> 4, c = n & 15, p = k & 63, im = k >> 6, m = tp + 1;
        const float wr = CCr[c * 64 + p] * PWr[m * 64 + p] - CCi[c * 64 + p] * PWi[m * 64 + p], wi = CCr[c * 64 + p] * PWi[m * 64 + p] + CCi[c * 64 + p] * PWr[m * 64 + p];
        HM[e] = (bf16)f2bf(im ? -wi : wr); }
    __syncthreads();
}

__device__ __forceinline__ void ssm_v2(const KA& A, const Ctx& F, int l, int b, int g) {
    bf16* PS = (bf16*)(F.ws + WS_PS);
    float* ZF = (float*)F.lds;
    const unsigned char* base = F.ws + WS_SSM + (size_t)(l * 16 + g) * SSG_BYTES;
    const bf16* TM = (const bf16*)(base + SSG_TM); const bf16* GM = (const bf16*)(base + SSG_GM); const bf16* HM = (const bf16*)(base + SSG_HM); const float* lam = (const float*)(base + SSG_LAM);
    const int lane = F.lane, w = F.wave, r32 = lane & 31, hh = lane >> 5;
    const size_t tok0 = (size_t)b * SEQ + 512 * w;
    bf16x8_t uf[16];
    { const bf16* up = PS + (tok0 + 16 * r32) * PSW + C_SSM + 16 * g + 8 * hh;
#pragma unroll
      for (int s = 0; s < 16; ++s) uf[s] = *(const bf16x8_t*)(up + (size_t)s * PSW); }
#pragma unroll 1
    for (int nt = 0; nt < 4; ++nt) {
        f32x16 acc = {};
        const bf16* gp = GM + (size_t)(32 * nt + r32) * 256 + 8 * hh;
#pragma unroll
        for (int s = 0; s < 16; ++s) acc = __builtin_amdgcn_mfma_f32_32x32x16_bf16(uf[s], *(const bf16x8_t*)(gp + 16 * s), acc, 0, 0, 0);
#pragma unroll
        for (int q = 0; q < 16; ++q) ZF[(32 * w + crow16(q, hh)) * ZS + 32 * nt + r32] = acc[q];
    }
    __syncthreads();
    if (w == 0) { const float lr = lam[lane], li = lam[64 + lane]; float xr = 0.f, xi = 0.f;
#pragma unroll 8
        for (int j = 0; j < 256; ++j) { const float zr = ZF[j * ZS + lane], zi = ZF[j * ZS + 64 + lane];
            ZF[j * ZS + lane] = xr; ZF[j * ZS + 64 + lane] = xi;
            const float nr = lr * xr - li * xi + zr, ni = lr * xi + li * xr + zi; xr = nr; xi = ni; } }
    __syncthreads();
    bf16x8_t xf[8];
    { const float* zp = ZF + (32 * w + r32) * ZS + 8 * hh;
#pragma unroll
      for (int s = 0; s < 8; ++s) { const f32x4 a0 = *(const f32x4*)(zp + 16 * s), a1 = *(const f32x4*)(zp + 16 * s + 4);
          v4u pw; pw.x = cvtpk(a0[0], a0[1]); pw.y = cvtpk(a0[2], a0[3]); pw.z = cvtpk(a1[0], a1[1]); pw.w = cvtpk(a1[2], a1[3]); xf[s] = __builtin_bit_cast(bf16x8_t, pw); } }
#pragma unroll
    for (int nt = 0; nt < 8; ++nt) {
        f32x16 acc = {};
        const bf16* tp = TM + (size_t)(32 * nt + r32) * 256 + 8 * hh; const bf16* hp = HM + (size_t)(32 * nt + r32) * 128 + 8 * hh;
#pragma unroll
        for (int s = 0; s < 16; ++s) if (s <= 2 * nt + 1) acc = __builtin_amdgcn_mfma_f32_32x32x16_bf16(uf[s], *(const bf16x8_t*)(tp + 16 * s), acc, 0, 0, 0);
#pragma unroll
        for (int s = 0; s < 8; ++s) acc = __builtin_amdgcn_mfma_f32_32x32x16_bf16(xf[s], *(const bf16x8_t*)(hp + 16 * s), acc, 0, 0, 0);
        bf16* op = PS + (tok0 + 2 * nt + (r32 >> 4)) * PSW + C_SSM + 16 * g + (r32 & 15);
#pragma unroll
        for (int q = 0; q < 16; ++q) { const bf16 gv_ = (bf16)f2bf(gelu_tanh(acc[q])); if (!(F.dry && (DRY_SEL & 2))) op[(size_t)(16 * crow16(q, hh)) * PSW] = gv_; }
    }
    __syncthreads();
}
typedef GAS unsigned gu32;
#define RLX_AGENT __ATOMIC_RELAXED, __HIP_MEMORY_SCOPE_AGENT
#define XB_TMO      128
#define XB_XCNT(j)  (256  + 64 * (j))
#define XB_XSUB(j)  (1280 + 64 * (j))
#define XB_XGEN(j)  (2304 + 64 * (j))
#define XB_TOP      3328
#define XB_TOPGEN   3392
#define XCD_BAR_WORDS 3456
#define XB_SPIN_CAP (1u << 18)

__device__ __forceinline__ unsigned xb_ld(unsigned* p)              { return __hip_atomic_load(p, __ATOMIC_RELAXED, __HIP_MEMORY_SCOPE_AGENT); }
__device__ __forceinline__ unsigned xb_add(unsigned* p, unsigned v) { return __hip_atomic_fetch_add(p, v, __ATOMIC_RELAXED, __HIP_MEMORY_SCOPE_AGENT); }
__device__ __forceinline__ unsigned xb_xcc_id() { return (unsigned)__builtin_amdgcn_s_getreg((3 << 11) | 20) & 0xFu; }
#define XB_SPIN(cond, bar) do { unsigned _sp = 0; while (cond) { __builtin_amdgcn_s_sleep(1); \
    if ((++_sp & 255u) == 0u) { if (xb_ld(&(bar)[XB_TMO])) break; if (_sp > XB_SPIN_CAP) { atomicAdd(&(bar)[XB_TMO], 1u); break; } } } } while (0)

struct XcdBarrier {
    unsigned* bar; unsigned x;
    volatile LAS unsigned* st;
};

__device__ __forceinline__ XcdBarrier xcd_barrier_post(unsigned* bar, volatile LAS unsigned* st) {
    XcdBarrier b; b.bar = bar; b.x = xb_xcc_id(); b.st = st;
    if (threadIdx.x == 0) (void)xb_add(&bar[XB_XCNT(b.x)], 1u);
    return b;
}
__device__ __forceinline__ void xcd_barrier_complete(unsigned* bar, unsigned x, unsigned& nloc, unsigned& nx) {
    const unsigned G = gridDim.x * gridDim.y * gridDim.z;
    unsigned sum, cnt, mine, sp = 0u;
    for (;;) {
        sum = 0u; cnt = 0u; mine = 0u;
#pragma unroll
        for (unsigned j = 0; j < 16; ++j) { const unsigned c = xb_ld(&bar[XB_XCNT(j)]); sum += c; cnt += (c > 0u) ? 1u : 0u; mine = (j == x) ? c : mine; }
        if (sum == G) break;
        __builtin_amdgcn_s_sleep(1);
        if ((++sp & 255u) == 0u) { if (xb_ld(&bar[XB_TMO])) break; if (sp > XB_SPIN_CAP) { atomicAdd(&bar[XB_TMO], 1u); break; } }
    }
    nloc = mine > 0u ? mine : 1u; nx = cnt > 0u ? cnt : 1u;
}

__device__ __forceinline__ void xcd_barrier(const XcdBarrier& b) {
    asm volatile("s_waitcnt vmcnt(0)" ::: "memory");
    __syncthreads();
    if (threadIdx.x == 0) {
        unsigned* bar = b.bar;
        __builtin_amdgcn_s_waitcnt(0);
        unsigned nloc = b.st[0], nx = b.st[1];
        if (nloc == 0u) { xcd_barrier_complete(bar, b.x, nloc, nx); b.st[0] = nloc; b.st[1] = nx; }
        const unsigned old = xb_add(&bar[XB_XSUB(b.x)], 1u);
        const unsigned gen = old / nloc;
        if (old + 1u == (gen + 1u) * nloc) {
            __builtin_amdgcn_fence(__ATOMIC_RELEASE, "agent");
            asm volatile("s_waitcnt vmcnt(0)" ::: "memory");
            const unsigned og = xb_add(&bar[XB_TOP], 1u);
            const unsigned tg = og / nx;
            if (og + 1u == (tg + 1u) * nx) xb_add(&bar[XB_TOPGEN], 1u);
            else XB_SPIN(xb_ld(&bar[XB_TOPGEN]) == tg, bar);
            __builtin_amdgcn_fence(__ATOMIC_ACQUIRE, "agent");
            xb_add(&bar[XB_XGEN(b.x)], 1u);
            asm volatile("s_waitcnt vmcnt(0)" ::: "memory");
        } else {
            XB_SPIN(xb_ld(&bar[XB_XGEN(b.x)]) == gen, bar);
            __builtin_amdgcn_fence(__ATOMIC_ACQUIRE, "agent");
            asm volatile("s_waitcnt vmcnt(0)" ::: "memory");
        }
    }
    __syncthreads();
}

constexpr int PPL = 10, NPH = 2 + DEPTH * PPL;

__device__ __forceinline__ void run_phase(const KA& A, const Ctx& F, int ph) {
    PG8_LAS unsigned char* lds3 = (PG8_LAS unsigned char*)F.lds;
    bf16* XN = (bf16*)(F.ws + WS_XN); bf16* PS = (bf16*)(F.ws + WS_PS); bf16* SO = (bf16*)(F.ws + WS_SO);
    const int l = (ph - 1) / PPL, k = (ph == 0) ? 20 : (ph == NPH - 1 ? 21 : (ph - 1) % PPL);
    unsigned char* wl = F.ws + WS_W + (size_t)l * W_LAYER;
    const float* hin = (l == 0) ? A.in(0) : F.out;
    int ngemm = 0;
    if (k == 20) { phase_prep(A, F); for (int it = F.bid; it < 32; it += F.G) ssm_prep(A, F, it >> 4, it & 15); }
    else if (k == 21) phase_rmsnorm<true>(A, F, F.out, A.in(31), F.out);
    else if (k == 0) phase_rmsnorm<false>(A, F, hin, A.in(1) + l * D, XN);
    else if (k == 7) phase_rmsnorm<false>(A, F, F.out, A.in(28) + l * D, XN);
    else if (k == 2) rwkv_p1(A, F, l);
    else if (k == 3) {
        if (F.bid < 48) rwkv_scan(A, F, l, F.bid / 6, F.bid % 6);
        else if (F.bid < 176) { const int it = F.bid - 48; ssm_v2(A, F, l, it / 16, it % 16); }
        else attn_v2(A, F, F.bid - 176, F.G - 176);
    }
    else if (k == 4) { rwkv_p3(A, F); attn_finalize(A, F); ngemm = 1; }
    else if (k == 5) ngemm = 3;
    else ngemm = 1;
#pragma unroll 1
    for (int gi = 0; gi < ngemm; ++gi) {
        pg8::Gemm g; pg8::EpiAny E; E.kind = 0; E.gi = gi; E.ws = F.ws; E.base = hin; E.out = F.out;
        if (k == 1) { g = pg8::Gemm{XN, (const bf16*)(wl + WO_IN), NIN, D, D}; E.kind = 0; }
        else if (k == 4) { g = pg8::Gemm{PS + C_SSM, (const bf16*)(wl + WO_GLU), 512, 256, PSW}; E.kind = 4; }
        else if (k == 5) { E.kind = 1;
            if (gi == 0) g = pg8::Gemm{PS + C_Q, (const bf16*)(wl + WO_BA), D, 384, PSW};
            else if (gi == 1) g = pg8::Gemm{PS + C_RW, (const bf16*)(wl + WO_BR), D, 384, PSW};
            else g = pg8::Gemm{SO, (const bf16*)(wl + WO_BS), D, 256, 256}; }
        else if (k == 6) { g = pg8::Gemm{XN, (const bf16*)(wl + WO_OUT), D, D, D}; E.kind = 2; }
        else if (k == 8) { g = pg8::Gemm{XN, (const bf16*)(wl + WO_GU), 2 * FFH, D, D}; E.kind = 3; }
        else { g = pg8::Gemm{PS, (const bf16*)(wl + WO_DN), D, FFH, FFH}; E.kind = 2; E.base = F.out; }
        pg8::StaticOrder S; S.init(g.N, F.G, F.bid);
        pg8::gemm_phase<pg8::EpiAny, pg8::StaticOrder, true>(lds3, g, S, E);
    }
}

static_assert(pg8::EP_XN == WS_XN && pg8::EP_PS == WS_PS && pg8::EP_GT == WS_GT && pg8::EP_SO == WS_SO && pg8::EP_BR == WS_BR, "epilogue workspace offsets");

__global__ void __launch_bounds__(NTHREADS, 2) mega_fwd(Args args) {
    extern __shared__ __attribute__((aligned(16))) unsigned char lds[];
#if ONE_LAUNCH
    volatile LAS unsigned* misc = (volatile LAS unsigned*)((LAS unsigned char*)lds + MISC_OFF);
    if (threadIdx.x < 32) misc[threadIdx.x] = 0u;
    __syncthreads();
    XcdBarrier bar = xcd_barrier_post((unsigned*)(args.ws + WS_CTL) + CW_BAR, misc + 8);
#endif
#pragma unroll 1
    for (int ph = args.ph_lo; ph < args.ph_hi; ++ph) {
        int nrep_ = 1;
#ifdef REP_MASK
        { const int kk_ = (ph == 0 || ph == NPH - 1) ? 99 : (ph - 1) % PPL; const int ll_ = (ph - 1) / PPL;
          if ((kk_ < 16) && ((REP_MASK >> kk_) & 1) && !(kk_ == 6 && ll_ == 1)) nrep_ = 2; }
#endif
#pragma unroll 1
        for (int rp_ = 0; rp_ < nrep_; ++rp_) {
            KA A; A.p = (kptr_t)__builtin_amdgcn_kernarg_segment_ptr(); asm volatile("" : "+s"(A.p));
            int tid = threadIdx.x, bid = blockIdx.x, G = gridDim.x; asm volatile("" : "+v"(tid), "+s"(bid), "+s"(G));
            Ctx F;
            F.lds = lds; F.ws = A.ws(); F.out = A.out();
            F.tid = tid; F.lane = tid & 63; F.wave = __builtin_amdgcn_readfirstlane(tid >> 6); F.G = G; F.bid = bid; F.dry = (nrep_ == 2 && rp_ == 0) ? 1 : 0;
            run_phase(A, F, ph);
            __syncthreads();
        }
#if ONE_LAUNCH
        if (ph + 1 < args.ph_hi) {
#ifdef EXTRA_SYNCS
            for (int e_ = 0; e_ < EXTRA_SYNCS; ++e_) { XcdBarrier b2 = bar; asm volatile("" : "+s"(b2.bar)); xcd_barrier(b2); }
#endif
            if (ph == 0) { __threadfence(); cg::this_grid().sync(); }
            else { XcdBarrier b2 = bar; asm volatile("" : "+s"(b2.bar)); xcd_barrier(b2); } }
#endif
    }
}

extern "C" void kernel_launch(void* const* d_in, const int* in_sizes, int n_in, void* d_out, int out_size, void* d_ws, size_t ws_size, hipStream_t stream) {
    static int grid = 0;
    if (grid == 0) {
        if (n_in != 32 || in_sizes[0] != T * D || out_size != T * D || ws_size < WS_END) { fprintf(stderr, "kernel_launch: unexpected shapes (n_in %d, in0 %d, out %d, ws %zu); nothing launched\n", n_in, n_in > 0 ? in_sizes[0] : -1, out_size, ws_size); grid = -1; return; }
        int dev = 0, cus = 0, per_cu = 0;
        if (hipGetDevice(&dev) != hipSuccess || hipDeviceGetAttribute(&cus, hipDeviceAttributeMultiprocessorCount, dev) != hipSuccess) { grid = -1; return; }
        if (hipFuncSetAttribute((const void*)mega_fwd, hipFuncAttributeMaxDynamicSharedMemorySize, LDS_BYTES) != hipSuccess) { fprintf(stderr, "kernel_launch: hipFuncSetAttribute failed\n"); grid = -1; return; }
        if (hipOccupancyMaxActiveBlocksPerMultiprocessor(&per_cu, (const void*)mega_fwd, NTHREADS, LDS_BYTES) != hipSuccess || per_cu < 1) { fprintf(stderr, "kernel_launch: occupancy query says %d\n", per_cu); per_cu = 1; }
        (void)hipGetLastError();
        grid = cus;
        if (grid < 200) { fprintf(stderr, "kernel_launch: needs >= 200 CUs, got %d\n", grid); grid = -1; return; }
    }
    if (grid < 0) return;
    if (hipMemsetAsync((char*)d_ws + WS_CTL, 0, CTL_ZERO_BYTES, stream) != hipSuccess) { fprintf(stderr, "kernel_launch: hipMemsetAsync failed\n"); return; }
    Args a{};
    for (int i = 0; i < 32; ++i) a.in[i] = (const float*)d_in[i];
    a.out = (float*)d_out; a.ws = (unsigned char*)d_ws;
#if ONE_LAUNCH
    a.ph_lo = 0; a.ph_hi = NPH;
    void* kargs[] = {&a};
    hipError_t e = hipLaunchCooperativeKernel((const void*)mega_fwd, dim3(grid), dim3(NTHREADS), kargs, LDS_BYTES, stream);
    if (e != hipSuccess) fprintf(stderr, "kernel_launch: cooperative launch failed: %s (grid %d)\n", hipGetErrorString(e), grid);
#else
    for (int ph = 0; ph < NPH; ++ph) {
        a.ph_lo = ph; a.ph_hi = ph + 1;
        hipLaunchKernelGGL(mega_fwd, dim3(grid), dim3(NTHREADS), LDS_BYTES, stream, a);
    }
#endif
}
```

Before: 3.866 ms.

## Restructure RWKV chunk solve with MFMA inverse, dynamic attention work queue

The RWKV chunk kernel now computes per-wave partial cumulative decays in registers instead of a serial single-wave prefix over LDS. Its blocked triangular inverse is rebuilt as a sequence of MFMA products on bf16 tiles, replacing the scalar fp32 loops, with transposed LDS reads (ds_read_tr16) so tiles no longer need separate transposed copies. The windowed attention items are now pulled from an atomic work counter by all blocks once they finish their scan/SSM work, rather than only by a fixed tail of blocks. A DPP-based wave reduction replaces some swizzles. These changes aim to cut serial latency and load imbalance, but the inverse now runs in bf16 instead of fp32, which may cost accuracy, and the atomic counter must be reset between calls.

```diff
diff --git a/kernel.hip b/kernel.hip
--- a/kernel.hip
+++ b/kernel.hip
@@ -255,6 +255,7 @@
 
 constexpr int LDS_BYTES = 147456;
 constexpr int MISC_OFF = LDS_BYTES - 128;
+constexpr int CW_ATT = 1024;
 constexpr int CW_BAR = 4096;
 
 #define GAS __attribute__((address_space(1)))
@@ -273,7 +274,8 @@
 template <int M> __device__ __forceinline__ float shx(float v) { static_assert(M < 32, "shx: xor mask inside a 32-lane half"); return __int_as_float(__builtin_amdgcn_ds_swizzle(__float_as_int(v), (M << 10) | 0x1f)); }
 __device__ __forceinline__ float xsum32(float v) { auto r = __builtin_amdgcn_permlane32_swap(__float_as_uint(v), __float_as_uint(v), false, false); return __uint_as_float(r[0]) + __uint_as_float(r[1]); }
 __device__ __forceinline__ float xmax32(float v) { auto r = __builtin_amdgcn_permlane32_swap(__float_as_uint(v), __float_as_uint(v), false, false); return fmaxf(__uint_as_float(r[0]), __uint_as_float(r[1])); }
-__device__ __forceinline__ float wave_sum(float v) { v += shx<1>(v); v += shx<2>(v); v += shx<4>(v); v += shx<8>(v); v += shx<16>(v); return xsum32(v); }
+template <int CTRL> __device__ __forceinline__ float dppf(float v) { return __int_as_float(__builtin_amdgcn_update_dpp(0, __float_as_int(v), CTRL, 0xf, 0xf, true)); }
+__device__ __forceinline__ float wave_sum(float v) { v += dppf<0xB1>(v); v += dppf<0x4E>(v); v += dppf<0x141>(v); v += dppf<0x140>(v); v += shx<16>(v); return xsum32(v); }
 __device__ __forceinline__ float sigm(float x) { return 1.0f / (1.0f + __expf(-x)); }
 
 struct Args { const float* in[32]; float* out; unsigned char* ws; int ph_lo, ph_hi; };
@@ -563,12 +565,17 @@
 constexpr int ATT_VS = 96;
 constexpr int ATT_ITEMS = BATCH * 6 * 16;
 
-__device__ __forceinline__ void attn_v2(const KA& A, const Ctx& F, int blk, int nblk) {
+__device__ __forceinline__ void attn_v2(const KA& A, const Ctx& F, int l) {
     bf16* PS = (bf16*)(F.ws + WS_PS); float* LSE = (float*)(F.ws + WS_LSE);
     unsigned char* VI = F.lds;
     const int lane = F.lane, q = lane & 31, hh = lane >> 5, w = F.wave;
-#pragma unroll 1
-    for (int item = blk; item < ATT_ITEMS; item += nblk) {
+    unsigned* ctr = (unsigned*)(F.ws + WS_CTL) + CW_ATT + 64 * l + ((F.dry && (DRY_SEL & 2)) ? 32 : 0); volatile unsigned* slot = (volatile unsigned*)(F.lds + MISC_OFF + 64);
+#pragma unroll 1
+    for (;;) {
+        if (F.tid == 0) *slot = __hip_atomic_fetch_add(ctr, 1u, __ATOMIC_RELAXED, __HIP_MEMORY_SCOPE_AGENT);
+        __syncthreads();
+        const int item = (int)*slot;
+        if (item >= ATT_ITEMS) break;
         const int idx16 = item & 15, h = (item >> 4) % 6, b = item / 96;
         const int g = h >> 1, dsh = 2 * g, dil = 1 << dsh;
         const int bpr = 16 >> dsh, r = idx16 / bpr, i0 = (idx16 % bpr) * 256;
@@ -639,21 +646,31 @@
     }
 }
 constexpr int TS = 72;
-constexpr int RL_A = 0, RL_B = 9216, RL_K = 18432, RL_R = 27648, RL_AT = 36864, RL_VT = 46080, RL_BHT = 55296, RL_KHT = 64512,
-              RL_AAK = 73728, RL_ARB = 82944, RL_ARK = 92160, RL_AABF = 101376, RL_TF = 117760, RL_PB = 134144;
-constexpr int RL_TB = RL_A, RL_XT = RL_B, RL_WT = RL_K, RL_UT = RL_AAK;
-constexpr int RL_WLF = 73728, RL_ALF = 90112, RL_GF = 106496, RL_LW = 122880;
-static_assert(RL_LW + 16384 <= LDS_BYTES && RL_PB + 3072 <= LDS_BYTES, "rwkv LDS map");
+constexpr int TILE = 64 * TS * 2;
+constexpr int RL_A = 0 * TILE, RL_B = 1 * TILE, RL_K = 2 * TILE, RL_R = 3 * TILE, RL_V = 4 * TILE, RL_BH = 5 * TILE, RL_KH = 6 * TILE,
+              RL_AK = 7 * TILE, RL_RB = 8 * TILE, RL_RK = 9 * TILE, RL_AABF = 10 * TILE, RL_E1 = RL_AABF + 16384, RL_E2 = RL_E1 + TILE, RL_E3 = RL_E2 + TILE, RL_END = RL_E3 + TILE;
+constexpr int RL_D = RL_B, RL_LP = RL_K, RL_X = RL_E1, RL_M = RL_E2, RL_M2 = RL_E3, RL_S = RL_AK, RL_T = RL_K, RL_W = RL_E2, RL_U = RL_E3;
+constexpr int RL_WLF = RL_AK, RL_ALF = RL_WLF + 16384, RL_GF = RL_ALF + 16384, RL_TOT = RL_GF + 16384;
+static_assert(RL_END <= MISC_OFF && RL_TOT + 2048 <= MISC_OFF, "rwkv LDS map");
 constexpr int RW_ITEMS = BATCH * 6 * 64;
 #ifndef SEC
 #define SEC 0xFFFF
 #endif
 
 __device__ __forceinline__ bf16x8_t ldfrag(const unsigned char* tile, int row, int s, int hh) { return *(const bf16x8_t*)(tile + (row * TS + 16 * s + 8 * hh) * 2); }
-__device__ __forceinline__ f32x16 mm64(f32x16 acc, const unsigned char* At, int arow0, const unsigned char* Bt, int brow0, int ks, int lane) {
+__device__ __forceinline__ bf16x8_t ldfrag_tr(const unsigned char* tile, int n0, int s, int lane) {
+    const int hh = lane >> 5;
+    const unsigned char* p = tile + ((16 * s + 8 * hh + ((lane & 15) >> 2)) * TS + n0 + 16 * ((lane >> 4) & 1) + 4 * (lane & 3)) * 2;
+    const v4i16_t lo = ds_tr16(p), hi = ds_tr16(p + 4 * TS * 2);
+    return (bf16x8_t){lo[0], lo[1], lo[2], lo[3], hi[0], hi[1], hi[2], hi[3]};
+}
+template <bool AT, bool BT> __device__ __forceinline__ f32x16 mmx(f32x16 acc, const unsigned char* At, int m0, const unsigned char* Bt, int n0, int ks0, int ks1, int lane) {
     const int r = lane & 31, hh = lane >> 5;
 #pragma unroll
-    for (int s = 0; s < 4; ++s) if (s < ks) acc = __builtin_amdgcn_mfma_f32_32x32x16_bf16(ldfrag(At, arow0 + r, s, hh), ldfrag(Bt, brow0 + r, s, hh), acc, 0, 0, 0);
+    for (int s = 0; s < 4; ++s) if (s >= ks0 && s < ks1) {
+        const bf16x8_t a = AT ? ldfrag_tr(At, m0, s, lane) : ldfrag(At, m0 + r, s, hh);
+        const bf16x8_t b = BT ? ldfrag_tr(Bt, n0, s, lane) : ldfrag(Bt, n0 + r, s, hh);
+        acc = __builtin_amdgcn_mfma_f32_32x32x16_bf16(a, b, acc, 0, 0, 0); }
     return acc;
 }
 __device__ __forceinline__ void st_tileT(unsigned char* tile, int ncol, int m0, const f32x16& acc, int hh) {
@@ -667,14 +684,11 @@
 template <int ACT> __device__ __forceinline__ bf16x8_t lora_frag(const bf16* PS, size_t grow, bool first, int jcol, const float* mix) {
     float c[8], p[8];
     unpack8(*(const v4u*)(PS + grow * PSW + C_LORA + jcol), c);
-    if (first) {
-#pragma unroll
-        for (int e = 0; e < 8; ++e) p[e] = 0.f;
-    } else unpack8(*(const v4u*)(PS + (grow - 1) * PSW + C_LORA + jcol), p);
+    unpack8(*(const v4u*)(PS + (grow - (first ? 0 : 1)) * PSW + C_LORA + jcol), p);
     const f32x4 m0 = *(const f32x4*)(mix + 1152 + jcol), m1 = *(const f32x4*)(mix + 1152 + jcol + 4);
     float z[8];
 #pragma unroll
-    for (int e = 0; e < 8; ++e) { const float mm = e < 4 ? m0[e] : m1[e - 4]; float v = c[e] + (p[e] - c[e]) * mm;
+    for (int e = 0; e < 8; ++e) { const float mm = e < 4 ? m0[e] : m1[e - 4]; const float pe = first ? 0.f : p[e]; float v = c[e] + (pe - c[e]) * mm;
         if (ACT == 1) v = 1.0f - 2.0f / (__expf(2.0f * v) + 1.0f); else if (ACT == 2) v = sigm(v);
         z[e] = v; }
     return pack8(z);
@@ -692,6 +706,7 @@
 #else
     constexpr int sec_ = 0xFFFF;
 #endif
+    const bool wr_ = !(F.dry && (DRY_SEL & 1));
 #define RW_FENCE() do { __syncthreads(); asm volatile("" : "+v"(tid)); lane = tid & 63; r32 = lane & 31; hh = lane >> 5; hc = h * 64 + lane; } while (0)
 #pragma unroll 1
     for (int item = F.bid; item < RW_ITEMS; item += F.G) {
@@ -724,146 +739,150 @@
                     *(f32x4*)(ALp + o) = (f32x4){acca[4 * g4], acca[4 * g4 + 1], acca[4 * g4 + 2], acca[4 * g4 + 3]}; }
             }
         }
-        float rr[8], kn[8], vv[8], kk[8], bb[8], eadd[8];
+        float rr[8], kn[8], vv[8], kk[8], bb[8], eadd[8], lp[8];
         {
             const float mr = mix[hc], mk = mix[384 + hc], mv = mix[768 + hc];
-#pragma unroll
-            for (int i = 0; i < 8; ++i) { const int t = w + 8 * i; const size_t g = row0 + t;
-                const bf16* cp = PS + g * PSW + C_RW + hc;
-                const float cr = bf2f(cp[0]), ck = bf2f(cp[384]), cv = bf2f(cp[768]);
-                float pr, pk, pv;
-                if (t == 0) { if (j == 0) { pr = 0.f; pk = 0.f; pv = 0.f; } else { const bf16* bp = BRB + (size_t)(b * 64 + j - 1) * PSW + C_RW + hc; pr = bf2f(bp[0]); pk = bf2f(bp[384]); pv = bf2f(bp[768]); } }
-                else { const bf16* pp = cp - PSW; pr = bf2f(pp[0]); pk = bf2f(pp[384]); pv = bf2f(pp[768]); }
-                rr[i] = cr + (pr - cr) * mr; kn[i] = ck + (pk - ck) * mk; vv[i] = cv + (pv - cv) * mv; }
+            float pr, pk, pv;
+            if (w == 0) { if (j == 0) { pr = 0.f; pk = 0.f; pv = 0.f; } else { const bf16* bp = BRB + (size_t)(b * 64 + j - 1) * PSW + C_RW + hc; pr = bf2f(bp[0]); pk = bf2f(bp[384]); pv = bf2f(bp[768]); } }
+            else { const bf16* pp = PS + (row0 + 8 * w - 1) * PSW + C_RW + hc; pr = bf2f(pp[0]); pk = bf2f(pp[384]); pv = bf2f(pp[768]); }
+            float cr[8], ck[8], cv[8];
+#pragma unroll
+            for (int i = 0; i < 8; ++i) { const bf16* cp = PS + (row0 + 8 * w + i) * PSW + C_RW + hc; cr[i] = bf2f(cp[0]); ck[i] = bf2f(cp[384]); cv[i] = bf2f(cp[768]); }
+#pragma unroll
+            for (int i = 0; i < 8; ++i) { rr[i] = cr[i] + (pr - cr[i]) * mr; kn[i] = ck[i] + (pk - ck[i]) * mk; vv[i] = cv[i] + (pv - cv[i]) * mv; pr = cr[i]; pk = ck[i]; pv = cv[i]; }
         }
         RW_FENCE();
         if (sec_ & 2) {
-            const float* WLp = (const float*)(L + RL_WLF); const float* ALp = (const float*)(L + RL_ALF); const float* G = (const float*)(L + RL_GF); float* LW = (float*)(L + RL_LW);
+            const float* WLp = (const float*)(L + RL_WLF); const float* ALp = (const float*)(L + RL_ALF); const float* G = (const float*)(L + RL_GF); float* TOT = (float*)(L + RL_TOT);
             const float w0c = A.in(4)[l * 384 + hc], a0c = A.in(6)[l * 384 + hc], kkc = A.in(9)[l * 384 + hc], kac = A.in(10)[l * 384 + hc], rkc = A.in(11)[l * 384 + hc];
             const float lnw = A.in(12)[l * 384 + hc], lnb = A.in(13)[l * 384 + hc];
             bf16* EM = (bf16*)(F.ws + WS_REM) + (size_t)item * 4096;
-#pragma unroll
-            for (int i = 0; i < 8; ++i) { const int t = w + 8 * i; const int o = t * 64 + lane;
+            float run = 0.f;
+#pragma unroll
+            for (int i = 0; i < 8; ++i) { const int t = 8 * w + i; const int o = t * 64 + lane;
                 const float x = -(w0c + WLp[o]); const float sp = (x > 20.f) ? x : __logf(1.0f + __expf(x)); const float wv = -sp - 0.5f;
-                LW[o] = -__expf(wv);
+                run += -__expf(wv); lp[i] = run;
                 const float av = sigm(a0c + ALp[o]); const float gv = G[o];
-                float kq = kn[i] * kkc; const float nrm = sqrtf(wave_sum(kq * kq)); kq = kq / fmaxf(nrm, 1e-12f);
+                float kq = kn[i] * kkc; const float nrm = __builtin_amdgcn_sqrtf(wave_sum(kq * kq)); kq = kq * __builtin_amdgcn_rcpf(fmaxf(nrm, 1e-12f));
                 const float knew = kn[i] * (1.0f + (av - 1.0f) * kac);
                 const float bon = wave_sum(rr[i] * knew * rkc);
                 kk[i] = kq; bb[i] = kq * av; kn[i] = knew;
-                if (!(F.dry && (DRY_SEL & 1))) EM[o] = (bf16)f2bf(lnw * gv); eadd[i] = (lnb + bon * vv[i]) * gv; }
-        }
-        RW_FENCE();
-        if ((sec_ & 4) && w == 0) { float* LW = (float*)(L + RL_LW); float c[64];
-#pragma unroll
-            for (int t = 0; t < 64; ++t) c[t] = LW[t * 64 + lane];
-#pragma unroll
-            for (int t = 1; t < 64; ++t) c[t] += c[t - 1];
-#pragma unroll
-            for (int t = 0; t < 64; ++t) LW[t * 64 + lane] = c[t];
-            if (!(F.dry && (DRY_SEL & 1))) ((float*)(F.ws + WS_RGL))[(size_t)item * 64 + lane] = __expf(c[63]); }
+                if (wr_) EM[o] = (bf16)f2bf(lnw * gv); eadd[i] = (lnb + bon * vv[i]) * gv; }
+            TOT[w * 64 + lane] = run;
+        }
         RW_FENCE();
         if (sec_ & 8) {
-            const float* CU = (const float*)(L + RL_LW); const float cl = CU[63 * 64 + lane];
-            bf16* At = (bf16*)(L + RL_A), *Bt = (bf16*)(L + RL_B), *Kt = (bf16*)(L + RL_K), *Rt = (bf16*)(L + RL_R);
-            bf16* ATt = (bf16*)(L + RL_AT), *VTt = (bf16*)(L + RL_VT), *BHt = (bf16*)(L + RL_BHT), *KHt = (bf16*)(L + RL_KHT);
-#pragma unroll
-            for (int i = 0; i < 8; ++i) { const int t = w + 8 * i;
-                const float ct = CU[t * 64 + lane], cp = (t == 0) ? 0.f : CU[(t - 1) * 64 + lane];
+            const float* TOT = (const float*)(L + RL_TOT);
+            float off = 0.f, cl = 0.f;
+#pragma unroll
+            for (int q = 0; q < 8; ++q) { const float tq = TOT[q * 64 + lane]; cl += tq; if (q < w) off += tq; }
+            if (w == 7 && wr_) ((float*)(F.ws + WS_RGL))[(size_t)item * 64 + lane] = __expf(cl);
+            bf16* At = (bf16*)(L + RL_A), *Bt = (bf16*)(L + RL_B), *Kt = (bf16*)(L + RL_K), *Rt = (bf16*)(L + RL_R), *Vt = (bf16*)(L + RL_V), *BHt = (bf16*)(L + RL_BH), *KHt = (bf16*)(L + RL_KH);
+            float cp = off;
+#pragma unroll
+            for (int i = 0; i < 8; ++i) { const int o = (8 * w + i) * TS + lane;
+                const float ct = off + lp[i];
                 const float ep = __expf(cp), et = __expf(ct), ei = __expf(-ct), eh = __expf(cl - ct);
-                const bf16 av = (bf16)f2bf(-kk[i] * ep);
-                At[t * TS + lane] = av; ATt[lane * TS + t] = av;
-                Rt[t * TS + lane] = (bf16)f2bf(rr[i] * et);
-                Bt[t * TS + lane] = (bf16)f2bf(bb[i] * ei); Kt[t * TS + lane] = (bf16)f2bf(kn[i] * ei);
-                VTt[lane * TS + t] = (bf16)f2bf(vv[i]); BHt[lane * TS + t] = (bf16)f2bf(bb[i] * eh); KHt[lane * TS + t] = (bf16)f2bf(kn[i] * eh); }
+                At[o] = (bf16)f2bf(-kk[i] * ep); Rt[o] = (bf16)f2bf(rr[i] * et);
+                Bt[o] = (bf16)f2bf(bb[i] * ei); Kt[o] = (bf16)f2bf(kn[i] * ei);
+                Vt[o] = (bf16)f2bf(vv[i]); BHt[o] = (bf16)f2bf(bb[i] * eh); KHt[o] = (bf16)f2bf(kn[i] * eh);
+                cp = ct; }
         }
         RW_FENCE();
-#pragma unroll
-        for (int rep = 0; rep < ((sec_ & 16) ? 2 : 0); ++rep) { const int job = w + 8 * rep, prod = job >> 2, tt = (job >> 1) & 1, st = job & 1;
+        if (sec_ & 16) {
+#pragma unroll
+        for (int rep = 0; rep < 2; ++rep) { const int job = w + 8 * rep, prod = job >> 2, tt = (job >> 1) & 1, st = job & 1;
             f32x16 acc = {};
-            acc = mm64(acc, L + ((prod & 1) ? RL_K : RL_B), 32 * st, L + ((prod & 2) ? RL_R : RL_A), 32 * tt, 4, lane);
+            acc = mmx<false, false>(acc, L + ((prod & 1) ? RL_K : RL_B), 32 * st, L + ((prod & 2) ? RL_R : RL_A), 32 * tt, 0, 4, lane);
             const int t = 32 * tt + r32; const int incl = prod >> 1;
 #pragma unroll
             for (int g = 0; g < 16; ++g) { const int s = 32 * st + crow16(g, hh); if (!(s < t + incl)) acc[g] = 0.f; }
             if (prod == 0) { float* AF = (float*)(L + RL_AABF);
 #pragma unroll
                 for (int g4 = 0; g4 < 4; ++g4) *(f32x4*)(AF + t * 64 + 32 * st + 8 * g4 + 4 * hh) = (f32x4){acc[4 * g4], acc[4 * g4 + 1], acc[4 * g4 + 2], acc[4 * g4 + 3]};
-            } else st_tileT(L + (prod == 1 ? RL_AAK : (prod == 2 ? RL_ARB : RL_ARK)), t, 32 * st, acc, hh);
-        }
+            } else st_tileT(L + (prod == 1 ? RL_AK : (prod == 2 ? RL_RB : RL_RK)), t, 32 * st, acc, hh);
+        } }
         RW_FENCE();
         if (sec_ & 32) {
-            const float* AF = (const float*)(L + RL_AABF); float* TF = (float*)(L + RL_TF); float* PB = (float*)(L + RL_PB);
+            const float* AF = (const float*)(L + RL_AABF); bf16* Dt = (bf16*)(L + RL_D); bf16* LPt = (bf16*)(L + RL_LP);
             if (w == 0) {
                 const int I = lane >> 4, jc = lane & 15; float x[16];
 #pragma unroll
                 for (int r = 0; r < 16; ++r) { float s = (r == jc) ? 1.f : 0.f;
 #pragma unroll
                     for (int q = 0; q < 16; ++q) if (q < r) s += AF[(16 * I + r) * 64 + 16 * I + q] * x[q];
-                    x[r] = s; TF[(16 * I + r) * 64 + 16 * I + jc] = s; }
-            } else if (w >= 4) { const int tl = w - 4, tt = tl >> 1, it = tl & 1;
+                    x[r] = s; Dt[(16 * I + r) * TS + 16 * I + jc] = (bf16)f2bf(s); }
+            } else if (w < 4) {
+                for (int o = tid - 64; o < 4096; o += 192) { const int t = o >> 6, s = o & 63; const bool offd = (t >> 4) != (s >> 4);
+                    LPt[t * TS + s] = ((t >> 4) > (s >> 4)) ? (bf16)f2bf(AF[o]) : (bf16)0; if (offd) Dt[t * TS + s] = (bf16)0; }
+            } else { const int tl = w - 4, it = tl >> 1, tt = tl & 1;
                 f32x16 acc = {};
-                acc = mm64(acc, L + RL_AAK, 32 * tt, L + RL_VT, 32 * it, tt ? 4 : 2, lane);
-                st_tileT(L + RL_XT, 32 * it + r32, 32 * tt, acc, hh); }
-            RW_FENCE();
-#pragma unroll 1
-            for (int dist = 1; dist < 4; ++dist) { const int nb = 4 - dist;
-                for (int o = tid; o < nb * 256; o += NTHREADS) { const int J = o >> 8, I = J + dist, rw = (o >> 4) & 15, cc = o & 15; float s = 0.f;
-                    for (int Kb = J; Kb < I; ++Kb)
-#pragma unroll
-                        for (int m = 0; m < 16; ++m) s += AF[(16 * I + rw) * 64 + 16 * Kb + m] * TF[(16 * Kb + m) * 64 + 16 * J + cc];
-                    PB[o] = s; }
-                __syncthreads();
-                for (int o = tid; o < nb * 256; o += NTHREADS) { const int J = o >> 8, I = J + dist, rw = (o >> 4) & 15, cc = o & 15; float s = 0.f;
-#pragma unroll
-                    for (int m = 0; m < 16; ++m) s += TF[(16 * I + rw) * 64 + 16 * I + m] * PB[(J << 8) + m * 16 + cc];
-                    TF[(16 * I + rw) * 64 + 16 * J + cc] = s; }
-                __syncthreads();
+                acc = mmx<true, false>(acc, L + RL_V, 32 * it, L + RL_AK, 32 * tt, 0, tt ? 4 : 2, lane);
+                st_tileT(L + RL_X, 32 * tt + r32, 32 * it, acc, hh); }
+        }
+        RW_FENCE();
+        if (sec_ & 32) {
+#pragma unroll 1
+            for (int stg = 0; stg < 4; ++stg) {
+                const int pt = (stg == 0) ? RL_LP : (stg == 1 ? RL_M : (stg == 2 ? RL_M2 : RL_D));
+                const int qt = (stg == 0) ? RL_D : (stg == 3 ? RL_S : RL_M);
+                const int dt = (stg == 0) ? RL_M : (stg == 1 ? RL_M2 : (stg == 2 ? RL_S : RL_T));
+                if (w < 3) { const int st = (w == 2) ? 1 : 0, tt = (w == 0) ? 0 : 1;
+                    f32x16 acc = {};
+                    acc = mmx<true, false>(acc, L + pt, 32 * st, L + qt, 32 * tt, 2 * st, 2 * tt + 2, lane);
+                    const int t = 32 * tt + r32;
+                    if (stg == 2) {
+                        const bf16* Mt = (const bf16*)(L + RL_M); const bf16* M2t = (const bf16*)(L + RL_M2);
+#pragma unroll
+                        for (int g4 = 0; g4 < 4; ++g4) { const int s0 = 32 * st + 8 * g4 + 4 * hh; const v2u mv = *(const v2u*)(Mt + t * TS + s0), m2v = *(const v2u*)(M2t + t * TS + s0);
+                            const bool lowt = (tt > st);
+                            acc[4 * g4 + 0] += bflo(mv.x) + bflo(m2v.x) + ((s0 + 0 == t) ? 1.f : 0.f); acc[4 * g4 + 1] += bfhi(mv.x) + bfhi(m2v.x) + ((s0 + 1 == t) ? 1.f : 0.f);
+                            acc[4 * g4 + 2] += bflo(mv.y) + bflo(m2v.y) + ((s0 + 2 == t) ? 1.f : 0.f); acc[4 * g4 + 3] += bfhi(mv.y) + bfhi(m2v.y) + ((s0 + 3 == t) ? 1.f : 0.f); (void)lowt; }
+                    }
+                    st_tileT(L + dt, t, 32 * st, acc, hh); }
+                RW_FENCE();
             }
-            bf16* TB = (bf16*)(L + RL_TB);
-#pragma unroll
-            for (int e = 0; e < 8; ++e) { const int o = tid + NTHREADS * e, t = o >> 6, s = o & 63; TB[t * TS + s] = ((s >> 4) > (t >> 4)) ? (bf16)0 : (bf16)f2bf(TF[o]); }
-        }
-        RW_FENCE();
-        if (sec_ & 64) { const int mat = w >> 2, tl = w & 3, tt = tl >> 1, nt = tl & 1;
+        }
+        if (sec_ & 64) { const int mat = w >> 2, tl = w & 3, nt = tl >> 1, tt = tl & 1;
           f32x16 acc = {};
-          acc = mm64(acc, L + RL_TB, 32 * tt, L + (mat ? RL_XT : RL_AT), 32 * nt, tt ? 4 : 2, lane);
-          st_tileT(L + (mat ? RL_UT : RL_WT), 32 * nt + r32, 32 * tt, acc, hh); }
+          acc = mmx<true, false>(acc, L + (mat ? RL_X : RL_A), 32 * nt, L + RL_T, 32 * tt, 0, tt ? 4 : 2, lane);
+          st_tileT(L + (mat ? RL_U : RL_W), 32 * tt + r32, 32 * nt, acc, hh); }
         RW_FENCE();
         if (sec_ & 128) { const int tl = w & 3, ta = tl >> 1, tb2 = tl & 1;
           if (w < 4) {
               f32x16 acc = {};
-              acc = mm64(acc, L + RL_WT, 32 * ta, L + RL_BHT, 32 * tb2, 4, lane);
+              acc = mmx<true, true>(acc, L + RL_W, 32 * ta, L + RL_BH, 32 * tb2, 0, 4, lane);
               bf16* MC = (bf16*)(F.ws + WS_RMC) + (size_t)item * 4096;
 #pragma unroll
-              for (int g4 = 0; g4 < 4; ++g4) { v2u wv; wv.x = cvtpk(acc[4 * g4], acc[4 * g4 + 1]); wv.y = cvtpk(acc[4 * g4 + 2], acc[4 * g4 + 3]); if (!(F.dry && (DRY_SEL & 1))) *(v2u*)(MC + (32 * tb2 + r32) * 64 + 32 * ta + 8 * g4 + 4 * hh) = wv; }
+              for (int g4 = 0; g4 < 4; ++g4) { v2u wv; wv.x = cvtpk(acc[4 * g4], acc[4 * g4 + 1]); wv.y = cvtpk(acc[4 * g4 + 2], acc[4 * g4 + 3]); if (wr_) *(v2u*)(MC + (32 * tb2 + r32) * 64 + 32 * ta + 8 * g4 + 4 * hh) = wv; }
               f32x16 an = {};
-              an = mm64(an, L + RL_BHT, 32 * ta, L + RL_UT, 32 * tb2, 4, lane);
-              an = mm64(an, L + RL_KHT, 32 * ta, L + RL_VT, 32 * tb2, 4, lane);
+              an = mmx<true, true>(an, L + RL_BH, 32 * ta, L + RL_U, 32 * tb2, 0, 4, lane);
+              an = mmx<true, true>(an, L + RL_KH, 32 * ta, L + RL_V, 32 * tb2, 0, 4, lane);
               bf16* NT = (bf16*)(F.ws + WS_RNT) + (size_t)item * 4096;
 #pragma unroll
-              for (int g4 = 0; g4 < 4; ++g4) { v2u wv; wv.x = cvtpk(an[4 * g4], an[4 * g4 + 1]); wv.y = cvtpk(an[4 * g4 + 2], an[4 * g4 + 3]); if (!(F.dry && (DRY_SEL & 1))) *(v2u*)(NT + (32 * tb2 + r32) * 64 + 32 * ta + 8 * g4 + 4 * hh) = wv; }
+              for (int g4 = 0; g4 < 4; ++g4) { v2u wv; wv.x = cvtpk(an[4 * g4], an[4 * g4 + 1]); wv.y = cvtpk(an[4 * g4 + 2], an[4 * g4 + 3]); if (wr_) *(v2u*)(NT + (32 * tb2 + r32) * 64 + 32 * ta + 8 * g4 + 4 * hh) = wv; }
           } else {
               f32x16 acc = {};
-              acc = mm64(acc, L + RL_WT, 32 * ta, L + RL_ARB, 32 * tb2, tb2 ? 4 : 2, lane);
+              acc = mmx<true, false>(acc, L + RL_W, 32 * ta, L + RL_RB, 32 * tb2, 0, tb2 ? 4 : 2, lane);
               const int t = 32 * tb2 + r32; const bf16* Rt = (const bf16*)(L + RL_R);
               bf16* qd = PS + (row0 + t) * PSW + C_RW + h * 64;
 #pragma unroll
               for (int g4 = 0; g4 < 4; ++g4) { const int c0 = 32 * ta + 8 * g4 + 4 * hh; const v2u rv = *(const v2u*)(Rt + t * TS + c0);
-                  v2u wv; wv.x = cvtpk(acc[4 * g4] + bflo(rv.x), acc[4 * g4 + 1] + bfhi(rv.x)); wv.y = cvtpk(acc[4 * g4 + 2] + bflo(rv.y), acc[4 * g4 + 3] + bfhi(rv.y)); if (!(F.dry && (DRY_SEL & 1))) *(v2u*)(qd + c0) = wv; }
+                  v2u wv; wv.x = cvtpk(acc[4 * g4] + bflo(rv.x), acc[4 * g4 + 1] + bfhi(rv.x)); wv.y = cvtpk(acc[4 * g4 + 2] + bflo(rv.y), acc[4 * g4 + 3] + bfhi(rv.y)); if (wr_) *(v2u*)(qd + c0) = wv; }
               f32x16 ay = {};
-              ay = mm64(ay, L + RL_UT, 32 * ta, L + RL_ARB, 32 * tb2, tb2 ? 4 : 2, lane);
-              ay = mm64(ay, L + RL_VT, 32 * ta, L + RL_ARK, 32 * tb2, tb2 ? 4 : 2, lane);
+              ay = mmx<true, false>(ay, L + RL_U, 32 * ta, L + RL_RB, 32 * tb2, 0, tb2 ? 4 : 2, lane);
+              ay = mmx<true, false>(ay, L + RL_V, 32 * ta, L + RL_RK, 32 * tb2, 0, tb2 ? 4 : 2, lane);
               bf16* yd = PS + (row0 + t) * PSW + C_RW + 384 + h * 64;
 #pragma unroll
-              for (int g4 = 0; g4 < 4; ++g4) { v2u wv; wv.x = cvtpk(ay[4 * g4], ay[4 * g4 + 1]); wv.y = cvtpk(ay[4 * g4 + 2], ay[4 * g4 + 3]); if (!(F.dry && (DRY_SEL & 1))) *(v2u*)(yd + 32 * ta + 8 * g4 + 4 * hh) = wv; }
+              for (int g4 = 0; g4 < 4; ++g4) { v2u wv; wv.x = cvtpk(ay[4 * g4], ay[4 * g4 + 1]); wv.y = cvtpk(ay[4 * g4 + 2], ay[4 * g4 + 3]); if (wr_) *(v2u*)(yd + 32 * ta + 8 * g4 + 4 * hh) = wv; }
           }
 #pragma unroll
-          for (int i = 0; i < 8; ++i) { const int t = w + 8 * i; if (!(F.dry && (DRY_SEL & 1))) PS[(row0 + t) * PSW + C_RW + 768 + hc] = (bf16)f2bf(eadd[i]); }
+          for (int i = 0; i < 8; ++i) { if (wr_) PS[(row0 + 8 * w + i) * PSW + C_RW + 768 + hc] = (bf16)f2bf(eadd[i]); }
         }
         RW_FENCE();
     }
-}
 #undef RW_FENCE
+}
 
 constexpr int RW_PF = 4;
 constexpr size_t WS_RHS = WS_XN;
@@ -1130,7 +1149,8 @@
     else if (k == 3) {
         if (F.bid < 48) rwkv_scan(A, F, l, F.bid / 6, F.bid % 6);
         else if (F.bid < 176) { const int it = F.bid - 48; ssm_v2(A, F, l, it / 16, it % 16); }
-        else attn_v2(A, F, F.bid - 176, F.G - 176);
+        __syncthreads();
+        attn_v2(A, F, l);
     }
     else if (k == 4) { rwkv_p3(A, F); attn_finalize(A, F); ngemm = 1; }
     else if (k == 5) ngemm = 3;
@@ -1167,7 +1187,8 @@
         int nrep_ = 1;
 #ifdef REP_MASK
         { const int kk_ = (ph == 0 || ph == NPH - 1) ? 99 : (ph - 1) % PPL; const int ll_ = (ph - 1) / PPL;
-          if ((kk_ < 16) && ((REP_MASK >> kk_) & 1) && !(kk_ == 6 && ll_ == 1)) nrep_ = 2; }
+          if ((kk_ < 16) && ((REP_MASK >> kk_) & 1) && !(kk_ == 6 && ll_ == 1)) nrep_ = 2;
+          if (ph == 0 && ((REP_MASK >> 15) & 1)) nrep_ = 2; }
 #endif
 #pragma unroll 1
         for (int rp_ = 0; rp_ < nrep_; ++rp_) {
```

New measurement: 3.665 ms. 5.2% less time.
